# Kernel optimization log

Measured on AMD Instinct MI355X. Metric: run time of the kernel, lower is better.

The kernel has to match this reference:

```python
"""Hybrid decoder trunk: DEPTH layers of [adaLN-modulated RMSNorm -> parallel (dilated sliding-window attention | Mamba-2 SSD) branches merged by per-channel sigmoid gates -> output projection] and [adaLN-modulated RMSNorm -> SwiGLU FFN], then a final RMSNorm.

Inputs:  x (BATCH, SEQ, D_MODEL) float32, c (BATCH, D_MODEL) float32 conditioning vector, plus parameters.
Output:  (BATCH, SEQ, D_MODEL).
All token mixing is causal.
"""
import math
import jax, jax.numpy as jnp
from jax import lax
import numpy as np

D_MODEL = 2048
BATCH = 4
SEQ = 4096
DEPTH = 2

DILATED_GROUPS = ((128, 1), (512, 4), (2048, 16))
N_ATTN_GROUPS = len(DILATED_GROUPS)
HEADS_PER_GROUP = 4
HEAD_DIM = 128
N_ATTN_HEADS = N_ATTN_GROUPS * HEADS_PER_GROUP
QKV_W = N_ATTN_HEADS * HEAD_DIM
ATTN_OUT = HEADS_PER_GROUP * HEAD_DIM
REL_BUCKETS = 32
REL_MAX_DIST = 2048
D_INNER = 2 * D_MODEL
SSM_HEAD_DIM = 64
SSM_HEADS = D_INNER // SSM_HEAD_DIM
SSM_GROUPS = 8
D_STATE = 128
CONV_K = 4
CHUNK = 128
CONV_DIM = D_INNER + 2 * SSM_GROUPS * D_STATE
D_FF = ((8 * D_MODEL // 3 + 255) // 256) * 256
SPLITS = (QKV_W, QKV_W, QKV_W, D_INNER, CONV_DIM, SSM_HEADS, D_MODEL, D_MODEL)
N_IN = sum(SPLITS)
EPS = 1e-6


def rmsnorm(x, w):
    x32 = x.astype(jnp.float32)
    y = x32 * lax.rsqrt(jnp.mean(x32 * x32, axis=-1, keepdims=True) + EPS)
    return (y * w.astype(jnp.float32)).astype(x.dtype)


def t5_bucket(dist):
    """Unidirectional T5 bucket of a non-negative token distance."""
    exact = REL_BUCKETS // 2
    n = jnp.maximum(dist, 1).astype(jnp.float32)
    large = exact + (jnp.log(n / exact) / math.log(REL_MAX_DIST / exact)
                     * (REL_BUCKETS - exact)).astype(jnp.int32)
    large = jnp.minimum(large, REL_BUCKETS - 1)
    return jnp.where(dist < exact, dist, large)


def dilated_window_attention(q, k, v, bias_table, window, dilation):
    """Causal dilated sliding window: query t attends keys t - j*dilation, j = 0..window/dilation.
    Keys are gathered by stride (positions grouped by residue mod dilation), then a banded
    block pattern is swept over each residue subsequence.
    q, k, v: (B, S, Hg, Dh); bias_table: (REL_BUCKETS, Hg).
    Returns normalised output (B, S, Hg, Dh) and log softmax denominator (B, S, Hg)."""
    B, S, Hg, Dh = q.shape
    blk = window // dilation
    unit = blk * dilation
    Sp = -(-S // unit) * unit
    L = Sp // dilation
    nb = L // blk

    def to_blocks(t):
        t = jnp.pad(t, ((0, 0), (0, Sp - S), (0, 0), (0, 0)))
        t = t.reshape(B, L, dilation, Hg, Dh).transpose(0, 2, 1, 3, 4)
        return t.reshape(B, dilation, nb, blk, Hg, Dh)

    qb, kb, vb = to_blocks(q), to_blocks(k), to_blocks(v)

    def with_prev(t):
        prev = jnp.pad(t[:, :, :-1], ((0, 0), (0, 0), (1, 0), (0, 0), (0, 0), (0, 0)))
        return jnp.concatenate([prev, t], axis=3)

    kk, vv = with_prev(kb), with_prev(vb)
    logits = jnp.einsum('brnqhd,brnkhd->brnhqk', qb, kk).astype(jnp.float32) / math.sqrt(Dh)

    qi = jnp.arange(blk)[:, None]
    kj = jnp.arange(2 * blk)[None, :]
    steps = blk + qi - kj
    band = (steps >= 0) & (steps <= blk)
    first = (jnp.arange(nb) == 0)[:, None, None]
    valid = band[None] & ~(first & (kj < blk)[None])
    bucket = t5_bucket(jnp.clip(steps, 0, blk) * dilation)
    bias = bias_table[bucket].astype(jnp.float32).transpose(2, 0, 1)

    logits = jnp.where(valid[None, None, :, None], logits + bias[None, None, None], -jnp.inf)
    m = jnp.max(logits, axis=-1, keepdims=True)
    p = jnp.exp(logits - m)
    s = jnp.sum(p, axis=-1, keepdims=True)
    o = jnp.einsum('brnhqk,brnkhd->brnqhd', (p / s).astype(v.dtype), vv)
    lse = (m + jnp.log(s))[..., 0]

    o = o.reshape(B, dilation, L, Hg, Dh).transpose(0, 2, 1, 3, 4).reshape(B, Sp, Hg, Dh)[:, :S]
    lse = lse.transpose(0, 1, 2, 4, 3).reshape(B, dilation, L, Hg)
    lse = lse.transpose(0, 2, 1, 3).reshape(B, Sp, Hg)[:, :S]
    return o, lse


def ssd_chunked(xs, dt, A, Bm, Cm):
    """Mamba-2 SSD: h_t = exp(dt_t A) h_{t-1} + dt_t B_t x_t^T, y_t = C_t h_t, chunked form.
    xs: (B, S, H, P), dt: (B, S, H), A: (H,), Bm, Cm: (B, S, G, N). Returns (B, S, H, P) float32."""
    Bsz, S, H, P = xs.shape
    G, N = Bm.shape[2], Bm.shape[3]
    R = H // G
    nc = S // CHUNK
    f32 = jnp.float32
    x = xs.astype(f32).reshape(Bsz, nc, CHUNK, G, R, P)
    dtc = dt.astype(f32).reshape(Bsz, nc, CHUNK, G, R)
    Bc = Bm.astype(f32).reshape(Bsz, nc, CHUNK, G, N)
    Cc = Cm.astype(f32).reshape(Bsz, nc, CHUNK, G, N)
    acum = jnp.cumsum(dtc * A.astype(f32).reshape(G, R), axis=2)
    xdt = x * dtc[..., None]

    at = jnp.moveaxis(acum, 2, -1)
    seg = at[..., :, None] - at[..., None, :]
    tril = jnp.tril(jnp.ones((CHUNK, CHUNK), dtype=bool))
    Ldec = jnp.exp(jnp.where(tril, seg, -jnp.inf))
    cb = jnp.einsum('bclgn,bcsgn->bcgls', Cc, Bc)
    y_diag = jnp.einsum('bcgrls,bcsgrp->bclgrp', cb[:, :, :, None] * Ldec, xdt)

    decay_states = jnp.exp(acum[:, :, -1:] - acum)
    states = jnp.einsum('bclgn,bclgrp->bcgrpn', Bc, xdt * decay_states[..., None])
    chunk_decay = jnp.exp(acum[:, :, -1])

    def step(h, inp):
        st, dec = inp
        return h * dec[..., None, None] + st, h

    h0 = jnp.zeros_like(states[:, 0])
    _, prev = lax.scan(step, h0, (jnp.moveaxis(states, 1, 0), jnp.moveaxis(chunk_decay, 1, 0)))
    prev = jnp.moveaxis(prev, 0, 1)

    y_off = jnp.einsum('bclgn,bcgrpn,bclgr->bclgrp', Cc, prev, jnp.exp(acum))
    return (y_diag + y_off).reshape(Bsz, S, H, P)


def causal_depthwise_conv(u, w, b):
    S = u.shape[1]
    up = jnp.pad(u, ((0, 0), (CONV_K - 1, 0), (0, 0)))
    out = b
    for j in range(CONV_K):
        out = out + up[:, j:j + S] * w[j]
    return out


def mixer(h, rel_bias, w_in, conv_w, conv_b, dt_bias, a_log, d_skip, ssm_norm_w,
          w_attn_proj, w_ssm_proj, w_out):
    B, S, _ = h.shape
    proj = h @ w_in
    q, k, v, z, xbc, dt_raw, g_attn, g_ssm = jnp.split(
        proj, np.cumsum(SPLITS)[:-1].tolist(), axis=-1)

    q = q.reshape(B, S, N_ATTN_GROUPS, HEADS_PER_GROUP, HEAD_DIM)
    k = k.reshape(B, S, N_ATTN_GROUPS, HEADS_PER_GROUP, HEAD_DIM)
    v = v.reshape(B, S, N_ATTN_GROUPS, HEADS_PER_GROUP, HEAD_DIM)
    outs, lses = [], []
    for g, (window, dilation) in enumerate(DILATED_GROUPS):
        o, lse = dilated_window_attention(
            q[:, :, g], k[:, :, g], v[:, :, g],
            rel_bias[:, g * HEADS_PER_GROUP:(g + 1) * HEADS_PER_GROUP], window, dilation)
        outs.append(o)
        lses.append(lse)
    wts = jax.nn.softmax(jnp.stack(lses, axis=0), axis=0)
    attn = jnp.sum(wts[..., None] * jnp.stack(outs, axis=0).astype(jnp.float32), axis=0)
    attn = attn.astype(h.dtype).reshape(B, S, ATTN_OUT)

    xbc = jax.nn.silu(causal_depthwise_conv(xbc, conv_w, conv_b))
    xs, Bm, Cm = jnp.split(xbc, [D_INNER, D_INNER + SSM_GROUPS * D_STATE], axis=-1)
    xs = xs.reshape(B, S, SSM_HEADS, SSM_HEAD_DIM)
    dt = jax.nn.softplus(dt_raw.astype(jnp.float32) + dt_bias.astype(jnp.float32))
    A = -jnp.exp(a_log.astype(jnp.float32))
    y = ssd_chunked(xs, dt, A, Bm.reshape(B, S, SSM_GROUPS, D_STATE),
                    Cm.reshape(B, S, SSM_GROUPS, D_STATE))
    y = y + d_skip.astype(jnp.float32)[:, None] * xs.astype(jnp.float32)
    y = y.reshape(B, S, D_INNER) * jax.nn.silu(z.astype(jnp.float32))
    y = y.reshape(B, S, SSM_GROUPS, D_INNER // SSM_GROUPS)
    y = y * lax.rsqrt(jnp.mean(y * y, axis=-1, keepdims=True) + EPS)
    y = (y.reshape(B, S, D_INNER) * ssm_norm_w.astype(jnp.float32)).astype(h.dtype)

    merged = jax.nn.sigmoid(g_attn) * (attn @ w_attn_proj) + jax.nn.sigmoid(g_ssm) * (y @ w_ssm_proj)
    return merged @ w_out


def swiglu(h, w_ffn_in, w_ffn_out):
    hg, hu = jnp.split(h @ w_ffn_in, 2, axis=-1)
    return (jax.nn.silu(hg) * hu) @ w_ffn_out


def setup_inputs(seed: int = 0) -> dict:
    key = jax.random.key(seed)
    ks = jax.random.split(key, 24)
    f32 = jnp.float32

    def nrm(k, shape, s):
        return jax.random.normal(k, shape, f32) * s

    dt0 = jnp.exp(jax.random.uniform(ks[10], (DEPTH, SSM_HEADS), f32)
                  * (math.log(0.1) - math.log(0.001)) + math.log(0.001))
    return {
        "x": nrm(ks[0], (BATCH, SEQ, D_MODEL), 1.0),
        "c": nrm(ks[1], (BATCH, D_MODEL), 1.0),
        "rel_bias": nrm(ks[2], (REL_BUCKETS, N_ATTN_HEADS), 0.5),
        "norm1_w": 1.0 + nrm(ks[3], (DEPTH, D_MODEL), 0.05),
        "norm2_w": 1.0 + nrm(ks[4], (DEPTH, D_MODEL), 0.05),
        "w_mod": nrm(ks[5], (DEPTH, D_MODEL, 6 * D_MODEL), D_MODEL ** -0.5),
        "b_mod": nrm(ks[6], (DEPTH, 6 * D_MODEL), 0.01),
        "w_in": nrm(ks[7], (DEPTH, D_MODEL, N_IN), D_MODEL ** -0.5),
        "conv_w": nrm(ks[8], (DEPTH, CONV_K, CONV_DIM), CONV_K ** -0.5),
        "conv_b": nrm(ks[9], (DEPTH, CONV_DIM), 0.01),
        "dt_bias": dt0 + jnp.log(-jnp.expm1(-dt0)),
        "a_log": jnp.log(jax.random.uniform(ks[11], (DEPTH, SSM_HEADS), f32, 1.0, 16.0)),
        "d_skip": 1.0 + nrm(ks[12], (DEPTH, SSM_HEADS), 0.1),
        "ssm_norm_w": 1.0 + nrm(ks[13], (DEPTH, D_INNER), 0.05),
        "w_attn_proj": nrm(ks[14], (DEPTH, ATTN_OUT, D_MODEL), ATTN_OUT ** -0.5),
        "w_ssm_proj": nrm(ks[15], (DEPTH, D_INNER, D_MODEL), D_INNER ** -0.5),
        "w_out": nrm(ks[16], (DEPTH, D_MODEL, D_MODEL), D_MODEL ** -0.5),
        "w_ffn_in": nrm(ks[17], (DEPTH, D_MODEL, 2 * D_FF), D_MODEL ** -0.5),
        "w_ffn_out": nrm(ks[18], (DEPTH, D_FF, D_MODEL), D_FF ** -0.5),
        "final_norm_w": 1.0 + nrm(ks[19], (D_MODEL,), 0.05),
    }


def reference(x, c, rel_bias, norm1_w, norm2_w, w_mod, b_mod, w_in, conv_w, conv_b,
              dt_bias, a_log, d_skip, ssm_norm_w, w_attn_proj, w_ssm_proj, w_out,
              w_ffn_in, w_ffn_out, final_norm_w):
    c_act = jax.nn.silu(c)
    for l in range(DEPTH):
        mod = (c_act @ w_mod[l] + b_mod[l])[:, None, :]
        sh1, sc1, g1, sh2, sc2, g2 = jnp.split(mod, 6, axis=-1)
        h = rmsnorm(x, norm1_w[l]) * (1.0 + sc1) + sh1
        x = x + g1 * mixer(h, rel_bias, w_in[l], conv_w[l], conv_b[l], dt_bias[l], a_log[l],
                           d_skip[l], ssm_norm_w[l], w_attn_proj[l], w_ssm_proj[l], w_out[l])
        h = rmsnorm(x, norm2_w[l]) * (1.0 + sc2) + sh2
        x = x + g2 * swiglu(h, w_ffn_in[l], w_ffn_out[l])
    return rmsnorm(x, final_norm_w)
```

## Files before the change

kernel.hip:

```cpp
#include <hip/hip_runtime.h>
#include <hip/hip_cooperative_groups.h>
#include <cstdio>
#include <cstdint>
#include <cmath>
namespace cg = cooperative_groups;
namespace pg8 {
#define PG8_LAS __attribute__((address_space(3)))
typedef unsigned short bf16_t;
typedef short bf16x8 __attribute__((ext_vector_type(8)));
typedef float f32x4 __attribute__((ext_vector_type(4)));
typedef unsigned u32x4 __attribute__((ext_vector_type(4)));
constexpr int BM = 256, BK = 64, HALF = 128, HTB = HALF * BK * 2  , STAGE_BYTES = 8 * HTB, NXCD = 8, WGM = 8;

__host__ __device__ __forceinline__ int lds_byte(int r, int c) { const int st = (r >> 4) * 2 + (c >> 5), rr = r & 15, cc = c & 31, ob = rr * 64 + cc * 2; return st * 1024 + (ob ^ (((ob >> 9) & 1) << 5)); }
__host__ __device__ __forceinline__ void stage_rc(int b, int& R, int& C) { const int st = b / 1024, sb = b % 1024, swz = sb ^ (((sb >> 9) & 1) << 5); R = (st >> 1) * 16 + swz / 64; C = (st & 1) * 32 + (swz % 64) / 2; }
__host__ __device__ __forceinline__ int perm32(int rho) { const int n = rho >> 4, i = rho & 15; return 8 * (i >> 2) + 4 * n + (i & 3); }

struct Unit { int pm, pn; };
struct Gemm { const bf16_t* A; const bf16_t* Bt; int M, N, K, lda; };

struct StaticOrder {
    int nM, nN, nwg, G, c;
    __host__ __device__ void init(int M, int N, int G_, int c_) { nM = M / BM; nN = N / BM; nwg = nM * nN; G = G_; c = c_; }
    __host__ __device__ bool next(int i, Unit& u) const {
        const long L = (long)i * G + c; if (L >= nwg) return false;
        int wgid = (int)L; { const int q = nwg / NXCD, r = nwg % NXCD, xcd = wgid % NXCD, off = wgid / NXCD; wgid = (xcd < r ? xcd * (q + 1) : r * (q + 1) + (xcd - r) * q) + off; }
        const int nig = WGM * nN, gid = wgid / nig, fm = gid * WGM, gsz = (nM - fm) < WGM ? (nM - fm) : WGM;
        u.pm = fm + ((wgid % nig) % gsz); u.pn = (wgid % nig) / gsz; return true;
    }
    __device__ __forceinline__ void a_ready(const Unit&) const {}
    __device__ __forceinline__ void done(const Unit&) const {}
};

__device__ __forceinline__ unsigned cvt_pk_bf16(float lo, float hi) { unsigned r; asm volatile("v_cvt_pk_bf16_f32 %0, %1, %2" : "=v"(r) : "v"(lo), "v"(hi)); return r; }
__device__ __forceinline__ float bflo(unsigned u) { return __uint_as_float(u << 16); }
__device__ __forceinline__ float bfhi(unsigned u) { return __uint_as_float(u & 0xffff0000u); }
__device__ __forceinline__ float sigmoidf_(float x) { return __builtin_amdgcn_rcpf(1.f + __expf(-x)); }
__device__ __forceinline__ float siluf_(float x) { return x * __builtin_amdgcn_rcpf(1.f + __expf(-x)); }

constexpr int NPROJ = 19200;
struct EpiProj {
    static constexpr bool PERM = true, AFTER_DRAIN = false;
    bf16_t* O; float* DT;
    __device__ __forceinline__ void operator()(const f32x4 (&acc)[2][2][4][2], const Unit& u, int wr, int wc, int fr, int fq) const {
        const int row0 = u.pm * BM + wr * 64 + fr;
        if (u.pn == 74) {
            if (wc < 2) {
#pragma unroll
                for (int ai = 0; ai < 2; ++ai)
#pragma unroll
                    for (int m = 0; m < 4; ++m) { float* p = DT + (size_t)(row0 + ai * HALF + m * 16) * 64 + wc * 32 + 8 * fq;
                        *(f32x4*)p = acc[ai][0][m][0]; *(f32x4*)(p + 4) = acc[ai][0][m][1]; }
            }
            return;
        }
        const bool sg = u.pn >= 58, zs = u.pn >= 18 && u.pn < 34;
        const int col0 = u.pn * BM + wc * 32 + 8 * fq;
#pragma unroll
        for (int ai = 0; ai < 2; ++ai)
#pragma unroll
            for (int m = 0; m < 4; ++m) { bf16_t* rowp = O + (size_t)(row0 + ai * HALF + m * 16) * NPROJ + col0;
#pragma unroll
                for (int bj = 0; bj < 2; ++bj) { f32x4 v0 = acc[ai][bj][m][0], v1 = acc[ai][bj][m][1];
                    if (sg || zs) { f32x4 t0, t1;
#pragma unroll
                        for (int j = 0; j < 4; ++j) { t0[j] = __expf(-v0[j]); t1[j] = __expf(-v1[j]); }
#pragma unroll
                        for (int j = 0; j < 4; ++j) { t0[j] = __builtin_amdgcn_rcpf(1.f + t0[j]); t1[j] = __builtin_amdgcn_rcpf(1.f + t1[j]); }
                        if (sg) { v0 = t0; v1 = t1; } else { v0 = v0 * t0; v1 = v1 * t1; } }
                    u32x4 w; w.x = cvt_pk_bf16(v0[0], v0[1]); w.y = cvt_pk_bf16(v0[2], v0[3]); w.z = cvt_pk_bf16(v1[0], v1[1]); w.w = cvt_pk_bf16(v1[2], v1[3]);
                    *(u32x4*)(rowp + bj * HALF) = w; } }
    }
};
template <int MODE> struct EpiGate {
    static constexpr bool PERM = true, AFTER_DRAIN = false;
    bf16_t* O; int ldc; const bf16_t* G; int ldg;
    __device__ __forceinline__ void operator()(const f32x4 (&acc)[2][2][4][2], const Unit& u, int wr, int wc, int fr, int fq) const {
        const int row0 = u.pm * BM + wr * 64 + fr; const int col0 = u.pn * BM + wc * 32 + 8 * fq;
#pragma unroll
        for (int ai = 0; ai < 2; ++ai)
#pragma unroll
            for (int m = 0; m < 4; ++m) { const size_t row = (size_t)(row0 + ai * HALF + m * 16);
#pragma unroll
                for (int bj = 0; bj < 2; ++bj) { const int col = col0 + bj * HALF;
                    const u32x4 gv = *(const u32x4*)(G + row * ldg + col);
                    f32x4 v0 = acc[ai][bj][m][0], v1 = acc[ai][bj][m][1];
                    v0[0] *= bflo(gv.x); v0[1] *= bfhi(gv.x); v0[2] *= bflo(gv.y); v0[3] *= bfhi(gv.y);
                    v1[0] *= bflo(gv.z); v1[1] *= bfhi(gv.z); v1[2] *= bflo(gv.w); v1[3] *= bfhi(gv.w);
                    bf16_t* op = O + row * ldc + col;
                    if (MODE == 1) { const u32x4 ov = *(const u32x4*)op;
                        v0[0] += bflo(ov.x); v0[1] += bfhi(ov.x); v0[2] += bflo(ov.y); v0[3] += bfhi(ov.y);
                        v1[0] += bflo(ov.z); v1[1] += bfhi(ov.z); v1[2] += bflo(ov.w); v1[3] += bfhi(ov.w); }
                    u32x4 w; w.x = cvt_pk_bf16(v0[0], v0[1]); w.y = cvt_pk_bf16(v0[2], v0[3]); w.z = cvt_pk_bf16(v1[0], v1[1]); w.w = cvt_pk_bf16(v1[2], v1[3]);
                    *(u32x4*)op = w; } }
    }
};
struct EpiRes {
    static constexpr bool PERM = false, AFTER_DRAIN = false;
    const float* xin; float* out; const float* gate; int gstride;
    __device__ __forceinline__ void operator()(const f32x4 (&acc)[2][2][4][2], const Unit& u, int wr, int wc, int fr, int fq) const {
        const int row0 = u.pm * BM + wr * 64 + fr; const int col0 = u.pn * BM + wc * 32 + 4 * fq;
        const float* gp = gate + (size_t)(u.pm >> 4) * gstride + col0;
        f32x4 gv[2][2];
#pragma unroll
        for (int bj = 0; bj < 2; ++bj)
#pragma unroll
            for (int n = 0; n < 2; ++n) gv[bj][n] = *(const f32x4*)(gp + bj * HALF + n * 16);
#pragma unroll
        for (int ai = 0; ai < 2; ++ai)
#pragma unroll
            for (int m = 0; m < 4; ++m) { const size_t off = (size_t)(row0 + ai * HALF + m * 16) * 2048 + col0;
#pragma unroll
                for (int bj = 0; bj < 2; ++bj)
#pragma unroll
                    for (int n = 0; n < 2; ++n) { const f32x4 xv = *(const f32x4*)(xin + off + bj * HALF + n * 16);
                        *(f32x4*)(out + off + bj * HALF + n * 16) = xv + gv[bj][n] * acc[ai][bj][m][n]; } }
    }
};
struct EpiSwiglu {
    static constexpr bool PERM = true, AFTER_DRAIN = false;
    bf16_t* O; int ldc;
    __device__ __forceinline__ void operator()(const f32x4 (&acc)[2][2][4][2], const Unit& u, int wr, int wc, int fr, int fq) const {
        const int row0 = u.pm * BM + wr * 64 + fr; const int col0 = u.pn * HALF + wc * 32 + 8 * fq;
#pragma unroll
        for (int ai = 0; ai < 2; ++ai)
#pragma unroll
            for (int m = 0; m < 4; ++m) { bf16_t* op = O + (size_t)(row0 + ai * HALF + m * 16) * ldc + col0;
                f32x4 v0, v1;
#pragma unroll
                for (int j = 0; j < 4; ++j) { v0[j] = siluf_(acc[ai][0][m][0][j]) * acc[ai][1][m][0][j]; v1[j] = siluf_(acc[ai][0][m][1][j]) * acc[ai][1][m][1][j]; }
                u32x4 w; w.x = cvt_pk_bf16(v0[0], v0[1]); w.y = cvt_pk_bf16(v0[2], v0[3]); w.z = cvt_pk_bf16(v1[0], v1[1]); w.w = cvt_pk_bf16(v1[2], v1[3]);
                *(u32x4*)op = w; }
    }
};

template <class Epi, class Sched, bool ALIGN_EPI = false, bool SP2 = false>
__device__ __forceinline__ void gemm_phase(PG8_LAS unsigned char* lds, const Gemm g, const Sched& S, const Epi& E) {
    int tid = threadIdx.x; asm volatile("" : "+v"(tid)); const int wid = __builtin_amdgcn_readfirstlane(tid >> 6), lane = tid & 63, wr = wid >> 2, wc = wid & 3, fr = lane & 15, fq = lane >> 4;
    const int K = g.K, nt = K / BK;
    unsigned voffA[2], voffB[2];
#pragma unroll
    for (int i = 0; i < 2; ++i) { int R, C; stage_rc(tid * 16 + i * 8192, R, C); const int Rb = Epi::PERM ? ((R & ~31) + perm32(R & 31)) : R;
        voffA[i] = (unsigned)(R * g.lda + C) * 2u; voffB[i] = (unsigned)(Rb * K + C) * 2u; }
    const size_t kstep = (size_t)(BK * 2);
    const size_t hstepA = (size_t)HALF * g.lda * 2, hstepB = (size_t)HALF * K * 2;
    const size_t tstepA = 2 * hstepA, tstepB = 2 * hstepB;
    const unsigned ldsw = (unsigned)wid * 1024u;
    const int aoff = lds_byte(wr * 64 + fr, fq * 8), boff = lds_byte(wc * 32 + fr, fq * 8);
#define PG8_SA(b, h) (((b) * 2 + (h)) * HTB)
#define PG8_SB(b, h) ((4 + (b) * 2 + (h)) * HTB)
#define PG8_STAGE(bufoff, gbase, voff) do { _Pragma("unroll") for (int _i = 0; _i < 2; ++_i) \
        __builtin_amdgcn_global_load_lds((const unsigned*)((const char*)(gbase) + (voff)[_i]), (PG8_LAS unsigned*)(lds + (bufoff) + ldsw + _i * 8192), 16, 0, 0); } while (0)
#define PG8_LDA(dst, b, h) do { _Pragma("unroll") for (int m = 0; m < 4; ++m) _Pragma("unroll") for (int k = 0; k < 2; ++k) dst[m][k] = *(const PG8_LAS bf16x8*)(lds + PG8_SA(b, h) + aoff + m * 2048 + k * 1024); } while (0)
#define PG8_LDB(dst, b, h) do { _Pragma("unroll") for (int n = 0; n < 2; ++n) _Pragma("unroll") for (int k = 0; k < 2; ++k) dst[n][k] = *(const PG8_LAS bf16x8*)(lds + PG8_SB(b, h) + boff + n * 2048 + k * 1024); } while (0)
#define PG8_MMA(ai, bj, At, Bt) do { __builtin_amdgcn_s_setprio(1); _Pragma("unroll") for (int m = 0; m < 4; ++m) _Pragma("unroll") for (int n = 0; n < 2; ++n) _Pragma("unroll") for (int k = 0; k < 2; ++k) \
        acc[ai][bj][m][n] = __builtin_amdgcn_mfma_f32_16x16x32_bf16(Bt[n][k], At[m][k], acc[ai][bj][m][n], 0, 0, 0); __builtin_amdgcn_s_setprio(0); } while (0)
#define PG8_WAIT_V(n) asm volatile("s_waitcnt vmcnt(" #n ")" ::: "memory")
#define PG8_WAIT_L(n) asm volatile("s_waitcnt lgkmcnt(" #n ")" ::: "memory")
#define PG8_BAR __builtin_amdgcn_s_barrier()
#define PG8_SCHED __builtin_amdgcn_sched_barrier(0)
    Unit cur, nxt; int ui = 0;
    if (!S.next(0, cur)) return;
    f32x4 acc[2][2][4][2];
#pragma unroll
    for (int a = 0; a < 2; ++a)
#pragma unroll
        for (int b = 0; b < 2; ++b)
#pragma unroll
            for (int m = 0; m < 4; ++m)
#pragma unroll
                for (int n = 0; n < 2; ++n) acc[a][b][m][n] = (f32x4){0.f, 0.f, 0.f, 0.f};
    bf16x8 At[4][2], B0[2][2], B1[2][2];
    const char* cA = (const char*)g.A + (size_t)cur.pm * tstepA; const char* cB = (const char*)g.Bt + (size_t)cur.pn * tstepB;
    S.a_ready(cur);
    if constexpr (SP2) {
        PG8_STAGE(PG8_SB(0, 0), cB, voffB); PG8_STAGE(PG8_SB(0, 1), cB + hstepB, voffB); PG8_STAGE(PG8_SA(0, 0), cA, voffA); PG8_STAGE(PG8_SA(0, 1), cA + hstepA, voffA);
        if (wr == 1) PG8_BAR;
        PG8_WAIT_V(2); PG8_BAR;
        PG8_STAGE(PG8_SB(1, 0), cB + kstep, voffB); PG8_STAGE(PG8_SA(1, 0), cA + kstep, voffA); PG8_STAGE(PG8_SB(1, 1), cB + hstepB + kstep, voffB);
        PG8_WAIT_V(6); PG8_BAR;
    } else {
        PG8_STAGE(PG8_SB(0, 0), cB, voffB); PG8_STAGE(PG8_SA(0, 0), cA, voffA); PG8_STAGE(PG8_SB(0, 1), cB + hstepB, voffB); PG8_STAGE(PG8_SA(0, 1), cA + hstepA, voffA);
        if (wr == 1) PG8_BAR;
        PG8_WAIT_V(4); PG8_BAR;
        PG8_STAGE(PG8_SB(1, 0), cB + kstep, voffB); PG8_STAGE(PG8_SA(1, 0), cA + kstep, voffA); PG8_STAGE(PG8_SB(1, 1), cB + hstepB + kstep, voffB);
        PG8_WAIT_V(6); PG8_BAR;
    }
    for (;;) {
        const bool has_next = S.next(ui + 1, nxt);
        const char* nA = has_next ? (const char*)g.A + (size_t)nxt.pm * tstepA : cA; const char* nB = has_next ? (const char*)g.Bt + (size_t)nxt.pn * tstepB : cB;
        for (int t = 0; t < nt; t += 2) {
            const bool last = (t == nt - 2);
            const char* a1 = cA + (size_t)(t + 1) * kstep;
            const char* a2 = last ? nA : cA + (size_t)(t + 2) * kstep; const char* b2 = last ? nB : cB + (size_t)(t + 2) * kstep;
            const char* a3 = a2 + kstep; const char* b3 = b2 + kstep;
            if (last && has_next) S.a_ready(nxt);
            if constexpr (SP2) {
            PG8_LDB(B0, 0, 0); PG8_LDB(B1, 0, 1); PG8_SCHED; PG8_LDA(At, 0, 0); PG8_STAGE(PG8_SA(1, 1), a1 + hstepA, voffA);
            PG8_WAIT_V(8); PG8_WAIT_L(0); PG8_BAR; PG8_MMA(0, 0, At, B0); PG8_MMA(0, 1, At, B1); PG8_BAR; PG8_SCHED;
            PG8_LDA(At, 0, 1); PG8_STAGE(PG8_SB(0, 0), b2, voffB); PG8_STAGE(PG8_SB(0, 1), b2 + hstepB, voffB); PG8_STAGE(PG8_SA(0, 0), a2, voffA);
            PG8_WAIT_V(8); PG8_WAIT_L(0); PG8_BAR; PG8_MMA(1, 0, At, B0); PG8_MMA(1, 1, At, B1); PG8_BAR; PG8_SCHED;
            PG8_LDB(B0, 1, 0); PG8_LDB(B1, 1, 1); PG8_SCHED; PG8_LDA(At, 1, 0); PG8_STAGE(PG8_SA(0, 1), a2 + hstepA, voffA);
            PG8_WAIT_V(8); PG8_WAIT_L(0); PG8_BAR; PG8_MMA(0, 0, At, B0); PG8_MMA(0, 1, At, B1); PG8_BAR; PG8_SCHED;
            PG8_LDA(At, 1, 1); PG8_STAGE(PG8_SB(1, 0), b3, voffB); PG8_STAGE(PG8_SB(1, 1), b3 + hstepB, voffB); PG8_STAGE(PG8_SA(1, 0), a3, voffA);
            PG8_WAIT_V(8); PG8_WAIT_L(0); PG8_BAR; PG8_MMA(1, 0, At, B0); PG8_MMA(1, 1, At, B1); PG8_BAR; PG8_SCHED;
            } else {
            PG8_LDB(B0, 0, 0); PG8_SCHED; PG8_LDA(At, 0, 0); PG8_STAGE(PG8_SA(1, 1), a1 + hstepA, voffA);
            PG8_WAIT_L(8); PG8_BAR; PG8_WAIT_L(0); PG8_MMA(0, 0, At, B0); PG8_BAR; PG8_SCHED;
            PG8_LDB(B1, 0, 1); PG8_STAGE(PG8_SB(0, 0), b2, voffB);
            PG8_BAR; PG8_WAIT_L(0); PG8_MMA(0, 1, At, B1); PG8_BAR;
            PG8_LDA(At, 0, 1); PG8_STAGE(PG8_SA(0, 0), a2, voffA);
            PG8_BAR; PG8_WAIT_L(0); PG8_MMA(1, 0, At, B0); PG8_BAR; PG8_SCHED;
            PG8_STAGE(PG8_SB(0, 1), b2 + hstepB, voffB);
            PG8_WAIT_V(6); PG8_BAR; PG8_MMA(1, 1, At, B1); PG8_BAR;
            PG8_LDB(B0, 1, 0); PG8_SCHED; PG8_LDA(At, 1, 0); PG8_STAGE(PG8_SA(0, 1), a2 + hstepA, voffA);
            PG8_WAIT_L(8); PG8_BAR; PG8_WAIT_L(0); PG8_MMA(0, 0, At, B0); PG8_BAR; PG8_SCHED;
            PG8_LDB(B1, 1, 1); PG8_STAGE(PG8_SB(1, 0), b3, voffB);
            PG8_BAR; PG8_WAIT_L(0); PG8_MMA(0, 1, At, B1); PG8_BAR;
            PG8_LDA(At, 1, 1); PG8_STAGE(PG8_SA(1, 0), a3, voffA);
            PG8_BAR; PG8_WAIT_L(0); PG8_MMA(1, 0, At, B0); PG8_BAR; PG8_SCHED;
            PG8_STAGE(PG8_SB(1, 1), b3 + hstepB, voffB);
            PG8_WAIT_V(6); PG8_BAR; PG8_MMA(1, 1, At, B1); PG8_BAR;
            }
        }
        if constexpr (ALIGN_EPI) { if (wr == 0) PG8_BAR; }
        if constexpr (!Epi::AFTER_DRAIN) { E(acc, cur, wr, wc, fr, fq); S.done(cur); }
        if (!has_next) break;
#pragma unroll
        for (int a = 0; a < 2; ++a)
#pragma unroll
            for (int b = 0; b < 2; ++b)
#pragma unroll
                for (int m = 0; m < 4; ++m)
#pragma unroll
                    for (int n = 0; n < 2; ++n) acc[a][b][m][n] = (f32x4){0.f, 0.f, 0.f, 0.f};
        cur = nxt; cA = nA; cB = nB; ++ui;
        if constexpr (ALIGN_EPI) { if (wr == 1) PG8_BAR; }
    }
    PG8_WAIT_V(0);
    if constexpr (!ALIGN_EPI) { if (wr == 0) PG8_BAR; }
    PG8_BAR;
    if constexpr (Epi::AFTER_DRAIN) { E.fused(acc, cur, wr, wc, fr, fq, lds, wid, lane); S.done(cur); }
#undef PG8_SA
#undef PG8_SB
#undef PG8_STAGE
#undef PG8_LDA
#undef PG8_LDB
#undef PG8_MMA
#undef PG8_WAIT_V
#undef PG8_WAIT_L
#undef PG8_BAR
#undef PG8_SCHED
}
}
#define LAS __attribute__((address_space(3)))
typedef unsigned short bf16_t;
typedef short bf16x8 __attribute__((ext_vector_type(8)));
typedef short s16x4 __attribute__((ext_vector_type(4)));
typedef float f32x4 __attribute__((ext_vector_type(4)));
typedef unsigned u32x4 __attribute__((ext_vector_type(4)));
typedef unsigned u32x2 __attribute__((ext_vector_type(2)));
using pg8::cvt_pk_bf16; using pg8::bflo; using pg8::bfhi; using pg8::siluf_;

constexpr int D_MODEL = 2048, SEQ = 4096, M_TOK = 16384;
constexpr int NPROJ = pg8::NPROJ;
constexpr int N_IN = 19008, D_FF = 5632;
constexpr int COL_Q = 0, COL_K = 1536, COL_V = 3072, COL_Z = 4608, COL_XBC = 8704, COL_GA = 14848, COL_GS = 16896;
constexpr int NPHASE = 22;

constexpr size_t MiB = 1u << 20;
constexpr size_t WS_CTL = 0, CTL_ZERO_BYTES = 1 * MiB;
constexpr size_t WS_MOD = 65536;
constexpr size_t WS_LSE = 1 * MiB;
constexpr size_t WS_DT = 2 * MiB;
constexpr size_t WS_W = 8 * MiB;
constexpr size_t WO_IN = 0, WO_A = 78643200, WO_S = 80740352, WO_O = 97517568, WO_FI = 105906176, WO_FO = 152043520, WL_BYTES = 175112192;
constexpr size_t WS_H = WS_W + 2 * WL_BYTES;
constexpr size_t WS_PROJ = WS_H + (size_t)M_TOK * 2048 * 2;
constexpr size_t WS_END = WS_PROJ + (size_t)M_TOK * NPROJ * 2;
constexpr int LDS_BYTES = 147456;

struct Args { const float* in[20]; float* out; unsigned char* ws; int ph_lo, ph_hi; };

__device__ __forceinline__ float wave_sum(float v) {
#pragma unroll
    for (int o = 1; o < 64; o <<= 1) v += __shfl_xor(v, o);
    return v;
}
__device__ __forceinline__ float wave_incl_scan(float v, int lane) {
#pragma unroll
    for (int o = 1; o < 64; o <<= 1) { const float t = __shfl_up(v, o); if (lane >= o) v += t; }
    return v;
}
typedef short v4i16_t __attribute__((ext_vector_type(4)));
__device__ __forceinline__ s16x4 ldtr(LAS unsigned char* p) { return __builtin_bit_cast(s16x4, __builtin_amdgcn_ds_read_tr16_b64_v4i16((LAS v4i16_t*)p)); }
__device__ __forceinline__ bf16x8 cat8(s16x4 lo, s16x4 hi) { return (bf16x8){lo[0], lo[1], lo[2], lo[3], hi[0], hi[1], hi[2], hi[3]}; }
__device__ __forceinline__ f32x4 mfma16(bf16x8 a, bf16x8 b, f32x4 c) { return __builtin_amdgcn_mfma_f32_16x16x32_bf16(a, b, c, 0, 0, 0); }
#define LDS_WAIT() asm volatile("s_waitcnt lgkmcnt(0)" ::: "memory")

__device__ __forceinline__ void tr_item(const float* W, int Nsrc, bf16_t* WT, int K, int k0, int s0, int n0, LAS float* scr, int lane) {
    const int c = lane & 7;
    if (s0 < 0) {
#pragma unroll
        for (int j = 0; j < 4; ++j) { const int n = (lane >> 3) + 8 * j; *(u32x4*)(WT + (size_t)(n0 + n) * K + k0 + 8 * c) = (u32x4){0u, 0u, 0u, 0u}; }
        return;
    }
    { const float* wp = W + (size_t)(k0 + (lane >> 5)) * Nsrc + s0 + (lane & 31); float v[32];
#pragma unroll
        for (int i = 0; i < 32; ++i) v[i] = wp[(size_t)(2 * i) * Nsrc];
#pragma unroll
        for (int i = 0; i < 32; ++i) scr[(2 * i + (lane >> 5)) * 33 + (lane & 31)] = v[i]; }
    LDS_WAIT();
#pragma unroll
    for (int j = 0; j < 4; ++j) { const int n = (lane >> 3) + 8 * j; const LAS float* s = scr + (8 * c) * 33 + n;
        u32x4 o; o.x = cvt_pk_bf16(s[0 * 33], s[1 * 33]); o.y = cvt_pk_bf16(s[2 * 33], s[3 * 33]); o.z = cvt_pk_bf16(s[4 * 33], s[5 * 33]); o.w = cvt_pk_bf16(s[6 * 33], s[7 * 33]);
        *(u32x4*)(WT + (size_t)(n0 + n) * K + k0 + 8 * c) = o; }
    LDS_WAIT();
}

__device__ __forceinline__ void phase_prep(const Args& a, LAS unsigned char* lds, int tid, int lane, int wave, int bx, int G) {
    float* MOD = (float*)(a.ws + WS_MOD);
    const float* cin = a.in[1]; const float* w_mod = a.in[5]; const float* b_mod = a.in[6];
    LAS f32x4* red = (LAS f32x4*)lds;
    for (int it = bx; it < 256; it += G) {
        const int l = it >> 7, c96 = it & 127;
        const int par = lane >= 24 ? 1 : 0, cl = lane - 24 * par; const bool act = lane < 48;
        const float* Wm = w_mod + (size_t)l * 2048 * 12288 + c96 * 96 + (act ? cl : 0) * 4;
        const int k0 = wave * 256 + par;
        f32x4 acc0 = {0.f, 0.f, 0.f, 0.f}, acc1 = acc0, acc2 = acc0, acc3 = acc0;
#pragma unroll 8
        for (int kk = 0; kk < 128; ++kk) { const int k = k0 + 2 * kk; const f32x4 wv = *(const f32x4*)(Wm + (size_t)k * 12288);
            acc0 += siluf_(cin[k]) * wv; acc1 += siluf_(cin[2048 + k]) * wv; acc2 += siluf_(cin[4096 + k]) * wv; acc3 += siluf_(cin[6144 + k]) * wv; }
        if (act) { LAS f32x4* rp = red + ((wave * 2 + par) * 4) * 24 + cl; rp[0] = acc0; rp[24] = acc1; rp[48] = acc2; rp[72] = acc3; }
        __syncthreads();
        if (tid < 384) { const int b = tid / 96, ci = tid % 96; float s = b_mod[l * 12288 + c96 * 96 + ci];
#pragma unroll
            for (int w = 0; w < 16; ++w) s += ((const LAS float*)lds)[((w * 4 + b) * 24 + (ci >> 2)) * 4 + (ci & 3)];
            MOD[(size_t)(l * 4 + b) * 12288 + c96 * 96 + ci] = s; }
        __syncthreads();
    }
    LAS float* scr = (LAS float*)(lds + wave * 8704);
    const int gw = bx * 8 + wave, NGW = G * 8;
    constexpr int IPL = 19200 + 512 + 4096 + 2048 + 11264 + 5632;
    for (int it = gw; it < 2 * IPL; it += NGW) {
        const int l = it / IPL; int r = it % IPL;
        unsigned char* wb = a.ws + WS_W + (size_t)l * WL_BYTES;
        if (r < 19200) { const int kb = r / 600, nb = r % 600, n0 = nb * 32;
            const int s0 = n0 < 14848 ? n0 : (n0 < 18944 ? n0 + 64 : (n0 < 19008 ? 14848 + (n0 - 18944) : -1));
            tr_item(a.in[7] + (size_t)l * 2048 * N_IN, N_IN, (bf16_t*)(wb + WO_IN), 2048, kb * 64, s0, n0, scr, lane); continue; }
        r -= 19200;
        if (r < 512) { const int kb = r >> 6, nb = r & 63; tr_item(a.in[14] + (size_t)l * 512 * 2048, 2048, (bf16_t*)(wb + WO_A), 512, kb * 64, nb * 32, nb * 32, scr, lane); continue; }
        r -= 512;
        if (r < 4096) { const int kb = r >> 6, nb = r & 63; tr_item(a.in[15] + (size_t)l * 4096 * 2048, 2048, (bf16_t*)(wb + WO_S), 4096, kb * 64, nb * 32, nb * 32, scr, lane); continue; }
        r -= 4096;
        if (r < 2048) { const int kb = r >> 6, nb = r & 63; tr_item(a.in[16] + (size_t)l * 2048 * 2048, 2048, (bf16_t*)(wb + WO_O), 2048, kb * 64, nb * 32, nb * 32, scr, lane); continue; }
        r -= 2048;
        if (r < 11264) { const int kb = r / 352, nb = r % 352, n0 = nb * 32, t = n0 >> 8, j = n0 & 255;
            const int s0 = j < 128 ? 128 * t + j : D_FF + 128 * t + (j - 128);
            tr_item(a.in[17] + (size_t)l * 2048 * 2 * D_FF, 2 * D_FF, (bf16_t*)(wb + WO_FI), 2048, kb * 64, s0, n0, scr, lane); continue; }
        r -= 11264;
        { const int kb = r >> 6, nb = r & 63; tr_item(a.in[18] + (size_t)l * D_FF * 2048, 2048, (bf16_t*)(wb + WO_FO), D_FF, kb * 64, nb * 32, nb * 32, scr, lane); }
    }
}

template <bool FINAL>
__device__ __forceinline__ void phase_norm(const float* x, const float* w, const float* sc, const float* sh, bf16_t* H, float* outf, int lane, int gw, int NGW) {
    for (int blk = gw; blk < M_TOK / 8; blk += NGW) {
        const int m0 = blk * 8, b = m0 >> 12;
        f32x4 A[8], B[8];
#pragma unroll
        for (int j = 0; j < 8; ++j) { const int col = 4 * (lane + 64 * j); A[j] = *(const f32x4*)(w + col);
            if (!FINAL) { const f32x4 scv = *(const f32x4*)(sc + (size_t)b * 12288 + col); A[j] = A[j] * (1.0f + scv); B[j] = *(const f32x4*)(sh + (size_t)b * 12288 + col); } }
        f32x4 v[8], nx[8];
        { const f32x4* xr = (const f32x4*)(x + (size_t)m0 * 2048) + lane;
#pragma unroll
            for (int j = 0; j < 8; ++j) nx[j] = xr[64 * j]; }
#pragma unroll 1
        for (int r = 0; r < 8; ++r) { const int m = m0 + r;
#pragma unroll
            for (int j = 0; j < 8; ++j) v[j] = nx[j];
            if (r + 1 < 8) { const f32x4* xr = (const f32x4*)(x + (size_t)(m + 1) * 2048) + lane;
#pragma unroll
                for (int j = 0; j < 8; ++j) nx[j] = xr[64 * j]; }
            float ss = 0.f;
#pragma unroll
            for (int j = 0; j < 8; ++j) ss += (v[j].x * v[j].x + v[j].y * v[j].y) + (v[j].z * v[j].z + v[j].w * v[j].w);
            ss = wave_sum(ss);
            const float rstd = 1.0f / sqrtf(ss * (1.0f / 2048.0f) + 1e-6f);
#pragma unroll
            for (int j = 0; j < 8; ++j) { const int col = 4 * (lane + 64 * j);
                if (FINAL) { *(f32x4*)(outf + (size_t)m * 2048 + col) = v[j] * rstd * A[j]; }
                else { const f32x4 o = v[j] * rstd * A[j] + B[j];
                    u32x2 pk; pk.x = cvt_pk_bf16(o.x, o.y); pk.y = cvt_pk_bf16(o.z, o.w);
                    *(u32x2*)(H + (size_t)m * 2048 + col) = pk; } }
        }
    }
}

__device__ __forceinline__ void att_decode(int u, int& g, int& b, int& hh, int& d, int& r, int& n) {
    g = u >> 9; const int rem = u & 511; b = rem >> 7; hh = (rem >> 5) & 3; const int bi = rem & 31;
    d = g == 0 ? 1 : (g == 1 ? 4 : 16); const int nb = 32 / d; r = bi / nb; n = bi % nb;
}
__device__ __forceinline__ void phase_attn(bf16_t* P, float* LSE, const float* rel_bias, LAS unsigned char* lds, int bx, int G, int tid_) {
    int tid = tid_; asm volatile("" : "+v"(tid)); const int lane = tid & 63, wave = __builtin_amdgcn_readfirstlane(tid >> 6);
    constexpr int RS = 272;
    LAS unsigned char* Ks = lds; LAS unsigned char* Vs = lds + 256 * RS; LAS float* biasT = (LAS float*)(lds + 2 * 256 * RS);
    const int l15 = lane & 15, q4 = lane >> 4, qi = 16 * wave + l15;
    int u = bx; if (u >= 1536) return;
    u32x4 kr[8], vr[8]; bf16x8 Qn[4];
#define ATT_LOAD(uu) do { int g_, b_, hh_, d_, r_, n_; att_decode((uu), g_, b_, hh_, d_, r_, n_); const int colq_ = g_ * 512 + hh_ * 128; \
        _Pragma("unroll") for (int i = 0; i < 8; ++i) { const int idx = tid + 512 * i, key = idx >> 4, ch = idx & 15; const int si = (n_ - 1) * 128 + key; \
            kr[i] = (u32x4){0u, 0u, 0u, 0u}; vr[i] = (u32x4){0u, 0u, 0u, 0u}; \
            if (n_ > 0 || i >= 4) { const bf16_t* rp = P + (size_t)(b_ * SEQ + si * d_ + r_) * NPROJ + colq_ + ch * 8; kr[i] = *(const u32x4*)(rp + COL_K); vr[i] = *(const u32x4*)(rp + COL_V); } } \
        { const bf16_t* qp_ = P + (size_t)(b_ * SEQ + (n_ * 128 + qi) * d_ + r_) * NPROJ + colq_; \
          _Pragma("unroll") for (int ks = 0; ks < 4; ++ks) Qn[ks] = *(const bf16x8*)(qp_ + 32 * ks + 8 * q4); } } while (0)
    ATT_LOAD(u);
    for (;;) {
        int g, b, hh, d, r, n; att_decode(u, g, b, hh, d, r, n);
        const int colq = g * 512 + hh * 128;
#pragma unroll
        for (int i = 0; i < 8; ++i) { const int idx = tid + 512 * i, key = idx >> 4, ch = idx & 15;
            *(LAS u32x4*)(Ks + key * RS + ch * 16) = kr[i]; *(LAS u32x4*)(Vs + key * RS + ch * 16) = vr[i]; }
        if (tid < 160) { const int steps = tid - 15; float bv = -INFINITY;
            if (steps >= 0 && steps <= 128) { const int dist = steps * d; int bk;
                if (dist < 16) bk = dist; else { const int lg = 16 + (int)(logf((float)dist / 16.0f) / 4.852030263919617f * 16.0f); bk = lg < 31 ? lg : 31; }
                bv = rel_bias[bk * 12 + g * 4 + hh]; }
            biasT[tid] = bv; }
        bf16x8 Qf[4];
#pragma unroll
        for (int ks = 0; ks < 4; ++ks) Qf[ks] = Qn[ks];
        __syncthreads();
        const int un = u + G;
        if (un < 1536) ATT_LOAD(un);
        const size_t tq = (size_t)(b * SEQ + (n * 128 + qi) * d + r);
        bf16_t* qp = P + tq * NPROJ + colq;
        f32x4 S[9];
        LAS unsigned char* kbase = Ks + (16 * wave + l15) * RS + q4 * 16;
#pragma unroll
        for (int tt = 0; tt < 9; ++tt) { S[tt] = (f32x4){0.f, 0.f, 0.f, 0.f};
#pragma unroll
            for (int ks = 0; ks < 4; ++ks) { const bf16x8 Kf = *(const LAS bf16x8*)(kbase + tt * 16 * RS + ks * 64); S[tt] = mfma16(Kf, Qf[ks], S[tt]); } }
        __builtin_amdgcn_sched_barrier(0);
        const float scale = 0.08838834764831845f;
        float mx = -INFINITY;
        {
            const LAS float* bp = biasT + (143 + l15 - 4 * q4);
#pragma unroll
            for (int tt = 0; tt < 9; ++tt)
#pragma unroll
                for (int e = 0; e < 4; ++e) S[tt][e] = S[tt][e] * scale + bp[-(16 * tt + e)];
            if (n == 0) {
#pragma unroll
                for (int tt = 0; tt < 9; ++tt)
#pragma unroll
                    for (int e = 0; e < 4; ++e) { if (wave + tt < 8) S[tt][e] = -INFINITY; }
            }
#pragma unroll
            for (int tt = 0; tt < 9; ++tt)
#pragma unroll
                for (int e = 0; e < 4; ++e) mx = fmaxf(mx, S[tt][e]);
        }
        mx = fmaxf(mx, __shfl_xor(mx, 16)); mx = fmaxf(mx, __shfl_xor(mx, 32));
        float sum = 0.f;
#pragma unroll
        for (int tt = 0; tt < 9; ++tt)
#pragma unroll
            for (int e = 0; e < 4; ++e) { const float p = __expf(S[tt][e] - mx); S[tt][e] = p; sum += p; }
        sum += __shfl_xor(sum, 16); sum += __shfl_xor(sum, 32);
        bf16x8 Pf[5];
#pragma unroll
        for (int kk = 0; kk < 5; ++kk) { u32x4 w; w.x = cvt_pk_bf16(S[2 * kk][0], S[2 * kk][1]); w.y = cvt_pk_bf16(S[2 * kk][2], S[2 * kk][3]);
            if (kk < 4) { w.z = cvt_pk_bf16(S[2 * kk + 1][0], S[2 * kk + 1][1]); w.w = cvt_pk_bf16(S[2 * kk + 1][2], S[2 * kk + 1][3]); } else { w.z = 0u; w.w = 0u; }
            Pf[kk] = __builtin_bit_cast(bf16x8, w); }
        const float inv = 1.0f / sum;
        LAS unsigned char* vbase = Vs + (16 * wave + 4 * q4 + (l15 >> 2)) * RS + (l15 & 3) * 8;
        bf16_t* op = qp + 4 * q4;
#pragma unroll
        for (int dt = 0; dt < 8; ++dt) { f32x4 o = {0.f, 0.f, 0.f, 0.f};
#pragma unroll
            for (int kk = 0; kk < 5; ++kk) {
                const s16x4 lo = ldtr(vbase + (32 * kk) * RS + dt * 32);
                s16x4 hi = {0, 0, 0, 0};
                if (kk < 4) hi = ldtr(vbase + (32 * kk + 16) * RS + dt * 32);
                o = mfma16(cat8(lo, hi), Pf[kk], o); }
            u32x2 pk; pk.x = cvt_pk_bf16(o[0] * inv, o[1] * inv); pk.y = cvt_pk_bf16(o[2] * inv, o[3] * inv);
            *(u32x2*)(op + 16 * dt) = pk;
            __builtin_amdgcn_sched_barrier(0); }
        if (q4 == 0) LSE[tq * 12 + g * 4 + hh] = mx + logf(sum);
        __syncthreads();
        if (un >= 1536) break;
        u = un;
    }
#undef ATT_LOAD
}

__device__ __forceinline__ void phase_convbc(const bf16_t* P, bf16_t* HBC, const float* conv_w, const float* conv_b, int tid, int bx, int G) {
    const int chunk = tid & 255, rh = tid >> 8, col = 4096 + chunk * 8;
    float cw[4][8], cbias[8];
#pragma unroll
    for (int e = 0; e < 8; ++e) { cbias[e] = conv_b[col + e];
#pragma unroll
        for (int j = 0; j < 4; ++j) cw[j][e] = conv_w[j * 6144 + col + e]; }
    for (int it = bx; it < M_TOK / 32; it += G) {
        const int r0 = it * 32 + rh * 16; const bool halo = (r0 & (SEQ - 1)) != 0;
        const bf16_t* src = P + (size_t)r0 * NPROJ + COL_XBC + col;
        u32x4 raw[19];
#pragma unroll
        for (int i = 0; i < 19; ++i) { raw[i] = (u32x4){0u, 0u, 0u, 0u}; if (i >= 3 || halo) raw[i] = *(const u32x4*)(src + (ptrdiff_t)(i - 3) * NPROJ); }
#pragma unroll
        for (int rr = 0; rr < 16; ++rr) { float o[8];
#pragma unroll
            for (int e = 0; e < 8; ++e) o[e] = cbias[e];
#pragma unroll
            for (int j = 0; j < 4; ++j) { const u32x4 rv = raw[rr + j];
                o[0] += bflo(rv.x) * cw[j][0]; o[1] += bfhi(rv.x) * cw[j][1]; o[2] += bflo(rv.y) * cw[j][2]; o[3] += bfhi(rv.y) * cw[j][3];
                o[4] += bflo(rv.z) * cw[j][4]; o[5] += bfhi(rv.z) * cw[j][5]; o[6] += bflo(rv.w) * cw[j][6]; o[7] += bfhi(rv.w) * cw[j][7]; }
#pragma unroll
            for (int e = 0; e < 8; ++e) o[e] = siluf_(o[e]);
            u32x4 w; w.x = cvt_pk_bf16(o[0], o[1]); w.y = cvt_pk_bf16(o[2], o[3]); w.z = cvt_pk_bf16(o[4], o[5]); w.w = cvt_pk_bf16(o[6], o[7]);
            *(u32x4*)(HBC + (size_t)(r0 + rr) * 2048 + chunk * 8) = w; }
    }
}

template <int VAR>
__device__ __forceinline__ void ssd_unit(bf16_t* P, const bf16_t* HBC, const float* DT, const float* conv_w, const float* conv_b, float dtb, float Aneg, float Dk,
                                         LAS unsigned char* lds, int b, int hd, int tid_, int lane_, int wave_) {
    int tid = tid_; asm volatile("" : "+v"(tid)); const int lane = tid & 63, wave = __builtin_amdgcn_readfirstlane(tid >> 6);
    constexpr int XS = 144, BS = 272;
    LAS unsigned char* Xs = lds; LAS unsigned char* Xw = lds + 18432; LAS unsigned char* Bm = lds + 36864; LAS unsigned char* Cm = lds + 71680; LAS unsigned char* Hs = lds + 106496;
    LAS float* scal = (LAS float*)(lds + 123904);
    const int g = hd >> 3, l15 = lane & 15, q4 = lane >> 4;
    const int xch = tid & 7, xr0 = (tid >> 3) * 2;
    const int xcol = hd * 64 + xch * 8;
    const int bcch = tid & 31, bcrow = tid >> 5;
    const int bccol = bcch < 16 ? g * 128 + bcch * 8 : 1024 + g * 128 + (bcch - 16) * 8;
    LAS unsigned char* bcdst = (bcch < 16 ? Bm + bcch * 16 : Cm + (bcch - 16) * 16) + bcrow * BS;
    LAS float* cwt = (LAS float*)(lds + 126976);
    if (tid < 320) { const int j = tid >> 6, cc = tid & 63; cwt[tid] = j < 4 ? conv_w[j * 6144 + hd * 64 + cc] : conv_b[hd * 64 + cc]; }
    for (int i = tid; i < 17408 / 16; i += 512) *(LAS u32x4*)(Hs + i * 16) = (u32x4){0u, 0u, 0u, 0u};
    f32x4 hacc[4];
#pragma unroll
    for (int pt = 0; pt < 4; ++pt) hacc[pt] = (f32x4){0.f, 0.f, 0.f, 0.f};
    u32x4 xraw[5], bcraw[8]; float dr0 = 0.f, dr1 = 0.f;
#define SSD_LOADS(c_) do { const int tok0_ = b * SEQ + (c_) * 128; \
        _Pragma("unroll") for (int i = 0; i < 5; ++i) { xraw[i] = (u32x4){0u, 0u, 0u, 0u}; \
            if (i >= 3 || (c_) > 0 || xr0 + i >= 3) xraw[i] = *(const u32x4*)(P + (size_t)(tok0_ + xr0 - 3 + i) * NPROJ + COL_XBC + xcol); } \
        if (wave == 0) { dr0 = DT[(size_t)(tok0_ + lane) * 64 + hd]; dr1 = DT[(size_t)(tok0_ + 64 + lane) * 64 + hd]; } } while (0)
#define SSD_LOADS_BC(c_) do { const int tok0_ = b * SEQ + (c_) * 128; \
        _Pragma("unroll") for (int i = 0; i < 8; ++i) bcraw[i] = *(const u32x4*)(HBC + (size_t)(tok0_ + bcrow + 16 * i) * 2048 + bccol); } while (0)
#define SSD_SCAN(par_) do { LAS float* dtv_ = scal + (par_) * 128; LAS float* acum_ = scal + 256 + (par_) * 128; LAS float* wl_ = scal + 512 + (par_) * 128; \
        const float x0 = dr0 + dtb, x1 = dr1 + dtb; \
        const float dt0 = x0 > 20.f ? x0 : log1pf(expf(x0)), dt1 = x1 > 20.f ? x1 : log1pf(expf(x1)); \
        const float s0 = wave_incl_scan(dt0 * Aneg, lane); const float tot0 = __shfl(s0, 63); \
        const float s1 = wave_incl_scan(dt1 * Aneg, lane) + tot0; const float tot = __shfl(s1, 63); \
        dtv_[lane] = dt0; dtv_[64 + lane] = dt1; acum_[lane] = s0 * 1.4426950408889634f; acum_[64 + lane] = s1 * 1.4426950408889634f;     \
        wl_[lane] = dt0 * __expf(tot - s0); wl_[64 + lane] = dt1 * __expf(tot - s1); } while (0)
    SSD_LOADS(0); SSD_LOADS_BC(0);
    if (wave == 0) SSD_SCAN(0);
    __syncthreads();
    for (int c = 0; c < 32; ++c) {
        const int par = c & 1;
        LAS float* dtv = scal + par * 128; LAS float* acum = scal + 256 + par * 128; LAS float* wl = scal + 512 + par * 128;
        const int tok0 = b * SEQ + c * 128;
        f32x4 o2[2][2];
        { const f32x4 ba = *(const LAS f32x4*)(cwt + 256 + xch * 8), bb = *(const LAS f32x4*)(cwt + 256 + xch * 8 + 4); o2[0][0] = ba; o2[0][1] = bb; o2[1][0] = ba; o2[1][1] = bb; }
#pragma unroll
        for (int j = 0; j < 4; ++j) { const f32x4 wa = *(const LAS f32x4*)(cwt + j * 64 + xch * 8), wb = *(const LAS f32x4*)(cwt + j * 64 + xch * 8 + 4);
#pragma unroll
            for (int rr = 0; rr < 2; ++rr) { const u32x4 rv = xraw[rr + j];
                o2[rr][0] += (f32x4){bflo(rv.x), bfhi(rv.x), bflo(rv.y), bfhi(rv.y)} * wa; o2[rr][1] += (f32x4){bflo(rv.z), bfhi(rv.z), bflo(rv.w), bfhi(rv.w)} * wb; } }
        { f32x4 t[2][2];
#pragma unroll
            for (int rr = 0; rr < 2; ++rr)
#pragma unroll
                for (int hq = 0; hq < 2; ++hq)
                    { const f32x4 ta = o2[rr][hq] * -1.4426950408889634f;
#pragma unroll
                      for (int e = 0; e < 4; ++e) t[rr][hq][e] = __builtin_amdgcn_exp2f(ta[e]); }
#pragma unroll
            for (int rr = 0; rr < 2; ++rr)
#pragma unroll
                for (int hq = 0; hq < 2; ++hq)
                    { const f32x4 tb = t[rr][hq] + 1.0f;
#pragma unroll
                      for (int e = 0; e < 4; ++e) t[rr][hq][e] = __builtin_amdgcn_rcpf(tb[e]); }
#pragma unroll
            for (int rr = 0; rr < 2; ++rr)
#pragma unroll
                for (int hq = 0; hq < 2; ++hq) o2[rr][hq] = o2[rr][hq] * t[rr][hq]; }
#pragma unroll
        for (int rr = 0; rr < 2; ++rr) { const f32x4 oa = o2[rr][0], ob = o2[rr][1];
            u32x4 w; w.x = cvt_pk_bf16(oa[0], oa[1]); w.y = cvt_pk_bf16(oa[2], oa[3]); w.z = cvt_pk_bf16(ob[0], ob[1]); w.w = cvt_pk_bf16(ob[2], ob[3]);
            *(LAS u32x4*)(Xs + (xr0 + rr) * XS + xch * 16) = w;
            const float f = wl[xr0 + rr]; const f32x4 pa = oa * f, pb = ob * f;
            w.x = cvt_pk_bf16(pa[0], pa[1]); w.y = cvt_pk_bf16(pa[2], pa[3]); w.z = cvt_pk_bf16(pb[0], pb[1]); w.w = cvt_pk_bf16(pb[2], pb[3]);
            *(LAS u32x4*)(Xw + (xr0 + rr) * XS + xch * 16) = w; }
#pragma unroll
        for (int i = 0; i < 8; ++i) *(LAS u32x4*)(bcdst + 16 * i * BS) = bcraw[i];
        __syncthreads();
        if (c + 1 < 32 && !(VAR & 2)) SSD_LOADS(c + 1);
        {
            const int lt = wave < 4 ? wave : 11 - wave;
            const int l = 16 * lt + l15; const float acl = acum[l];
            const size_t token = (size_t)(tok0 + l);
            bf16_t* zp = P + token * NPROJ + COL_Z + hd * 64 + 4 * q4;
            u32x2 zv[4];
#pragma unroll
            for (int pt = 0; pt < 4; ++pt) { zv[pt] = (u32x2){0x3f803f80u, 0x3f803f80u}; if (!(VAR & 1)) zv[pt] = *(const u32x2*)(zp + 16 * pt); }
            f32x4 Y[4];
#pragma unroll
            for (int pt = 0; pt < 4; ++pt) Y[pt] = (f32x4){0.f, 0.f, 0.f, 0.f};
            bf16x8 Cf[4];
            LAS unsigned char* cbase = Cm + l * BS + q4 * 16;
#pragma unroll
            for (int ks = 0; ks < 4; ++ks) Cf[ks] = *(const LAS bf16x8*)(cbase + ks * 64);
            LAS unsigned char* hbase = Hs + l15 * BS + q4 * 16;
#pragma unroll
            for (int pt = 0; pt < 4; ++pt)
#pragma unroll
                for (int ks = 0; ks < 4; ++ks) { const bf16x8 Hf = *(const LAS bf16x8*)(hbase + pt * 16 * BS + ks * 64); Y[pt] = mfma16(Hf, Cf[ks], Y[pt]); }
            const float eal = __builtin_amdgcn_exp2f(acl);
#pragma unroll
            for (int pt = 0; pt < 4; ++pt) Y[pt] *= eal;
            f32x4 Gt[8];
            f32x4 penv;
#pragma unroll
            for (int e = 0; e < 4; ++e) penv[e] = (4 * q4 + e <= l15) ? 0.f : 1e30f;
            LAS unsigned char* bbase = Bm + l15 * BS + q4 * 16;
#pragma unroll
            for (int st = 0; st < 8; ++st) { Gt[st] = (f32x4){0.f, 0.f, 0.f, 0.f};
                if (st <= lt) {
#pragma unroll
                    for (int ks = 0; ks < 4; ++ks) { const bf16x8 Bf = *(const LAS bf16x8*)(bbase + st * 16 * BS + ks * 64); Gt[st] = mfma16(Bf, Cf[ks], Gt[st]); }
                    const f32x4 as = *(const LAS f32x4*)(acum + 16 * st + 4 * q4), ds = *(const LAS f32x4*)(dtv + 16 * st + 4 * q4);
#pragma unroll
                    for (int e = 0; e < 1; ++e) { const float flagf = (st == lt) ? 1.0f : 0.0f;
                        const f32x4 dv = (acl - as) - penv * flagf;
                        f32x4 fv; fv[0] = __builtin_amdgcn_exp2f(dv[0]); fv[1] = __builtin_amdgcn_exp2f(dv[1]); fv[2] = __builtin_amdgcn_exp2f(dv[2]); fv[3] = __builtin_amdgcn_exp2f(dv[3]);
                        Gt[st] = Gt[st] * (fv * ds); }
                } }
            LAS unsigned char* xbase = Xs + (4 * q4 + (l15 >> 2)) * XS + (l15 & 3) * 8;
#pragma unroll
            for (int kk = 0; kk < 4; ++kk) {
                if (2 * kk <= lt) {
                    u32x4 w; w.x = cvt_pk_bf16(Gt[2 * kk][0], Gt[2 * kk][1]); w.y = cvt_pk_bf16(Gt[2 * kk][2], Gt[2 * kk][3]);
                    w.z = cvt_pk_bf16(Gt[2 * kk + 1][0], Gt[2 * kk + 1][1]); w.w = cvt_pk_bf16(Gt[2 * kk + 1][2], Gt[2 * kk + 1][3]);
                    const bf16x8 Pf = __builtin_bit_cast(bf16x8, w);
#pragma unroll
                    for (int pt = 0; pt < 4; ++pt) {
                        const s16x4 xlo = ldtr(xbase + (32 * kk) * XS + pt * 32);
                        const s16x4 xhi = ldtr(xbase + (32 * kk + 16) * XS + pt * 32);
                        Y[pt] = mfma16(cat8(xlo, xhi), Pf, Y[pt]); }
                } }
            if (c + 1 < 32 && !(VAR & 2)) SSD_LOADS_BC(c + 1);
#pragma unroll
            for (int pt = 0; pt < 4; ++pt) { const int p0 = 16 * pt + 4 * q4;
                const u32x2 xv = *(const LAS u32x2*)(Xs + l * XS + p0 * 2);
                const f32x4 xf = {bflo(xv.x), bfhi(xv.x), bflo(xv.y), bfhi(xv.y)}, zf = {bflo(zv[pt].x), bfhi(zv[pt].x), bflo(zv[pt].y), bfhi(zv[pt].y)};
                const f32x4 yv = (Y[pt] + Dk * xf) * zf;
                u32x2 pk; pk.x = cvt_pk_bf16(yv[0], yv[1]); pk.y = cvt_pk_bf16(yv[2], yv[3]); if (!(VAR & 1)) *(u32x2*)(zp + 16 * pt) = pk; else asm volatile("" :: "v"(pk.x), "v"(pk.y)); }
            const float et = __builtin_amdgcn_exp2f(acum[127]);
#pragma unroll
            for (int pt = 0; pt < 4; ++pt) hacc[pt] *= et;
            LAS unsigned char* btbase = Bm + (4 * q4 + (l15 >> 2)) * BS + (16 * wave + 4 * (l15 & 3)) * 2;
            LAS unsigned char* xwbase = Xw + (4 * q4 + (l15 >> 2)) * XS + (l15 & 3) * 8;
#pragma unroll
            for (int kk = 0; kk < 4; ++kk) {
                const s16x4 blo = ldtr(btbase + (32 * kk) * BS);
                const s16x4 bhi = ldtr(btbase + (32 * kk + 16) * BS);
                const bf16x8 Bf = cat8(blo, bhi);
#pragma unroll
                for (int pt = 0; pt < 4; ++pt) {
                    const s16x4 xlo = ldtr(xwbase + (32 * kk) * XS + pt * 32);
                    const s16x4 xhi = ldtr(xwbase + (32 * kk + 16) * XS + pt * 32);
                    hacc[pt] = mfma16(Bf, cat8(xlo, xhi), hacc[pt]); }
            }
        }
        if (wave == 0 && c + 1 < 32) SSD_SCAN(par ^ 1);
        __syncthreads();
#pragma unroll
        for (int pt = 0; pt < 4; ++pt) { u32x2 pk; pk.x = cvt_pk_bf16(hacc[pt][0], hacc[pt][1]); pk.y = cvt_pk_bf16(hacc[pt][2], hacc[pt][3]);
            *(LAS u32x2*)(Hs + (16 * pt + l15) * BS + (16 * wave + 4 * q4) * 2) = pk; }
    }
#undef SSD_LOADS
#undef SSD_LOADS_BC
#undef SSD_SCAN
    __syncthreads();
}

__device__ __forceinline__ void phase_attn_merge(bf16_t* P, const float* LSE, int lane, int gw, int NGW) {
    const int hh = lane >> 4, dd = (lane & 15) * 8;
#pragma unroll 2
    for (int m = gw; m < M_TOK; m += NGW) {
        bf16_t* op = P + (size_t)m * NPROJ + hh * 128 + dd;
        const float l0 = LSE[(size_t)m * 12 + hh], l1 = LSE[(size_t)m * 12 + 4 + hh], l2 = LSE[(size_t)m * 12 + 8 + hh];
        const u32x4 o0 = *(const u32x4*)op, o1 = *(const u32x4*)(op + 512), o2 = *(const u32x4*)(op + 1024);
        const float mx = fmaxf(l0, fmaxf(l1, l2)); float w0 = __expf(l0 - mx), w1 = __expf(l1 - mx), w2 = __expf(l2 - mx);
        const float inv = 1.0f / (w0 + w1 + w2); w0 *= inv; w1 *= inv; w2 *= inv;
        u32x4 w;
        w.x = cvt_pk_bf16(w0 * bflo(o0.x) + w1 * bflo(o1.x) + w2 * bflo(o2.x), w0 * bfhi(o0.x) + w1 * bfhi(o1.x) + w2 * bfhi(o2.x));
        w.y = cvt_pk_bf16(w0 * bflo(o0.y) + w1 * bflo(o1.y) + w2 * bflo(o2.y), w0 * bfhi(o0.y) + w1 * bfhi(o1.y) + w2 * bfhi(o2.y));
        w.z = cvt_pk_bf16(w0 * bflo(o0.z) + w1 * bflo(o1.z) + w2 * bflo(o2.z), w0 * bfhi(o0.z) + w1 * bfhi(o1.z) + w2 * bfhi(o2.z));
        w.w = cvt_pk_bf16(w0 * bflo(o0.w) + w1 * bflo(o1.w) + w2 * bflo(o2.w), w0 * bfhi(o0.w) + w1 * bfhi(o1.w) + w2 * bfhi(o2.w));
        *(u32x4*)op = w;
    }
}
__device__ __forceinline__ void phase_merge(bf16_t* P, const float* LSE, const float* nw, int lane, int gw, int NGW) {
    f32x4 wa[8], wb[8];
#pragma unroll
    for (int gg = 0; gg < 8; ++gg) { wa[gg] = *(const f32x4*)(nw + gg * 512 + lane * 8); wb[gg] = *(const f32x4*)(nw + gg * 512 + lane * 8 + 4); }
    for (int m = gw; m < M_TOK; m += NGW) {
        bf16_t* rp = P + (size_t)m * NPROJ;
        u32x4 yv[8];
#pragma unroll
        for (int gg = 0; gg < 8; ++gg) yv[gg] = *(const u32x4*)(rp + COL_Z + gg * 512 + lane * 8);
        float ss[8];
#pragma unroll
        for (int gg = 0; gg < 8; ++gg) { const u32x4 v = yv[gg];
            ss[gg] = (bflo(v.x) * bflo(v.x) + bfhi(v.x) * bfhi(v.x)) + (bflo(v.y) * bflo(v.y) + bfhi(v.y) * bfhi(v.y)) + (bflo(v.z) * bflo(v.z) + bfhi(v.z) * bfhi(v.z)) + (bflo(v.w) * bflo(v.w) + bfhi(v.w) * bfhi(v.w)); }
#pragma unroll
        for (int o = 1; o < 64; o <<= 1) {
#pragma unroll
            for (int gg = 0; gg < 8; ++gg) ss[gg] += __shfl_xor(ss[gg], o); }
#pragma unroll
        for (int gg = 0; gg < 8; ++gg) { const u32x4 v = yv[gg];
            const float rs = 1.0f / sqrtf(ss[gg] * (1.0f / 512.0f) + 1e-6f);
            u32x4 w; w.x = cvt_pk_bf16(bflo(v.x) * rs * wa[gg].x, bfhi(v.x) * rs * wa[gg].y); w.y = cvt_pk_bf16(bflo(v.y) * rs * wa[gg].z, bfhi(v.y) * rs * wa[gg].w);
            w.z = cvt_pk_bf16(bflo(v.z) * rs * wb[gg].x, bfhi(v.z) * rs * wb[gg].y); w.w = cvt_pk_bf16(bflo(v.w) * rs * wb[gg].z, bfhi(v.w) * rs * wb[gg].w);
            *(u32x4*)(rp + COL_Z + gg * 512 + lane * 8) = w; }
    }
}

#define GAS __attribute__((address_space(1)))
#define XB_TMO      128
#define XB_XCNT(j)  (256  + 64 * (j))
#define XB_XSUB(j)  (1280 + 64 * (j))
#define XB_XGEN(j)  (2304 + 64 * (j))
#define XB_TOP      3328
#define XB_TOPGEN   3392
#define XCD_BAR_WORDS 3456
#define XB_SPIN_CAP (1u << 18)

__device__ __forceinline__ unsigned xb_ld(unsigned* p)              { return __hip_atomic_load(p, __ATOMIC_RELAXED, __HIP_MEMORY_SCOPE_AGENT); }
__device__ __forceinline__ unsigned xb_add(unsigned* p, unsigned v) { return __hip_atomic_fetch_add(p, v, __ATOMIC_RELAXED, __HIP_MEMORY_SCOPE_AGENT); }
__device__ __forceinline__ unsigned xb_xcc_id() { return (unsigned)__builtin_amdgcn_s_getreg((3 << 11) | 20) & 0xFu; }
#define XB_SPIN(cond, bar) do { unsigned _sp = 0; while (cond) { __builtin_amdgcn_s_sleep(1); \
    if ((++_sp & 255u) == 0u) { if (xb_ld(&(bar)[XB_TMO])) break; if (_sp > XB_SPIN_CAP) { atomicAdd(&(bar)[XB_TMO], 1u); break; } } } } while (0)

struct XcdBarrier {
    unsigned* bar; unsigned x;
    volatile LAS unsigned* st;
};

__device__ __forceinline__ XcdBarrier xcd_barrier_post(unsigned* bar, volatile LAS unsigned* st) {
    XcdBarrier b; b.bar = bar; b.x = xb_xcc_id(); b.st = st;
    if (threadIdx.x == 0) (void)xb_add(&bar[XB_XCNT(b.x)], 1u);
    return b;
}
__device__ __forceinline__ void xcd_barrier_complete(unsigned* bar, unsigned x, unsigned& nloc, unsigned& nx) {
    const unsigned G = gridDim.x * gridDim.y * gridDim.z;
    unsigned sum, cnt, mine, sp = 0u;
    for (;;) {
        sum = 0u; cnt = 0u; mine = 0u;
#pragma unroll
        for (unsigned j = 0; j < 16; ++j) { const unsigned c = xb_ld(&bar[XB_XCNT(j)]); sum += c; cnt += (c > 0u) ? 1u : 0u; mine = (j == x) ? c : mine; }
        if (sum == G) break;
        __builtin_amdgcn_s_sleep(1);
        if ((++sp & 255u) == 0u) { if (xb_ld(&bar[XB_TMO])) break; if (sp > XB_SPIN_CAP) { atomicAdd(&bar[XB_TMO], 1u); break; } }
    }
    nloc = mine > 0u ? mine : 1u; nx = cnt > 0u ? cnt : 1u;
}

__device__ __forceinline__ void xcd_barrier(const XcdBarrier& b) {
    asm volatile("s_waitcnt vmcnt(0)" ::: "memory");
    __syncthreads();
    if (threadIdx.x == 0) {
        unsigned* bar = b.bar;
        __builtin_amdgcn_s_waitcnt(0);
        unsigned nloc = b.st[0], nx = b.st[1];
        if (nloc == 0u) { xcd_barrier_complete(bar, b.x, nloc, nx); b.st[0] = nloc; b.st[1] = nx; }
        const unsigned old = xb_add(&bar[XB_XSUB(b.x)], 1u);
        const unsigned gen = old / nloc;
        if (old + 1u == (gen + 1u) * nloc) {
            __builtin_amdgcn_fence(__ATOMIC_RELEASE, "agent");
            asm volatile("s_waitcnt vmcnt(0)" ::: "memory");
            const unsigned og = xb_add(&bar[XB_TOP], 1u);
            const unsigned tg = og / nx;
            if (og + 1u == (tg + 1u) * nx) xb_add(&bar[XB_TOPGEN], 1u);
            else XB_SPIN(xb_ld(&bar[XB_TOPGEN]) == tg, bar);
            __builtin_amdgcn_fence(__ATOMIC_ACQUIRE, "agent");
            xb_add(&bar[XB_XGEN(b.x)], 1u);
            asm volatile("s_waitcnt vmcnt(0)" ::: "memory");
        } else {
            XB_SPIN(xb_ld(&bar[XB_XGEN(b.x)]) == gen, bar);
            __builtin_amdgcn_fence(__ATOMIC_ACQUIRE, "agent");
            asm volatile("s_waitcnt vmcnt(0)" ::: "memory");
        }
    }
    __syncthreads();
}

#ifndef PROBE_MODE
#define PROBE_MODE 0
#endif
#ifndef PROBE_VAR
#define PROBE_VAR 0
#endif
#ifndef MK_SINGLE
#define MK_SINGLE 1
#endif
__global__ void __launch_bounds__(512, 2) fwd_kernel(Args a) {
    extern __shared__ __attribute__((aligned(16))) unsigned char lds_raw[];
    LAS unsigned char* lds = (LAS unsigned char*)lds_raw;
    cg::grid_group grid = cg::this_grid();
    const int bx = blockIdx.x, G = gridDim.x, NGW = G * 8;
    const int lo = a.ph_lo, hi = a.ph_hi;
    volatile LAS unsigned* MISC = (volatile LAS unsigned*)(lds + LDS_BYTES - 64);
    if (threadIdx.x < 16) MISC[threadIdx.x] = 0u;
    __syncthreads();
    const XcdBarrier xbar = xcd_barrier_post((unsigned*)(a.ws + WS_CTL), MISC);
#define PH_IDS int tid = threadIdx.x; asm volatile("" : "+v"(tid)); const int lane = tid & 63, wave = __builtin_amdgcn_readfirstlane(tid >> 6), gw = bx * 8 + wave; (void)lane; (void)gw
    unsigned char* ws = a.ws;
    float* MOD = (float*)(ws + WS_MOD); float* LSE = (float*)(ws + WS_LSE); float* DT = (float*)(ws + WS_DT);
    bf16_t* H = (bf16_t*)(ws + WS_H); bf16_t* P = (bf16_t*)(ws + WS_PROJ);
    float* out = a.out;
#define IN(k) (lo <= (k) && (k) < hi)
#define SEAM(k) do { if (IN(k) && IN((k) + 1)) xcd_barrier(xbar); } while (0)
    if (lo < -1000) grid.sync();
    if (IN(0)) { PH_IDS; phase_prep(a, lds, tid, lane, wave, bx, G); }
    SEAM(0);
#if PROBE_MODE == 5
    if (IN(0) && IN(1)) { { PH_IDS; phase_prep(a, lds, tid, lane, wave, bx, G); } grid.sync(); }
#endif
#pragma unroll 1
    for (int l = 0; l < 2; ++l) {
        const int pb = 1 + 10 * l;
        const float* mod = MOD + (size_t)l * 4 * 12288;
        unsigned char* wb = ws + WS_W + (size_t)l * WL_BYTES;
        const float* xin = (l == 0) ? a.in[0] : out;
        if (IN(pb + 0)) { PH_IDS; phase_norm<false>(xin, a.in[3] + l * 2048, mod + 2048, mod, H, nullptr, lane, gw, NGW); }
        SEAM(pb + 0);
#if PROBE_MODE == 6
        if (IN(pb + 0) && IN(pb + 1)) { { PH_IDS; phase_norm<false>(xin, a.in[3] + l * 2048, mod + 2048, mod, H, nullptr, lane, gw, NGW); } grid.sync(); }
#endif
        if (IN(pb + 1)) { pg8::Gemm g{H, (const bf16_t*)(wb + WO_IN), M_TOK, NPROJ, 2048, 2048}; pg8::StaticOrder S; S.init(M_TOK, NPROJ, G, bx);
            pg8::EpiProj E{P, DT}; pg8::gemm_phase<pg8::EpiProj, pg8::StaticOrder, true, true>(lds, g, S, E); }
        SEAM(pb + 1);
        if (IN(pb + 2)) { PH_IDS;
            phase_attn(P, LSE, a.in[2], lds, bx, G, tid);
            phase_convbc(P, H, a.in[8] + (size_t)l * 4 * 6144, a.in[9] + (size_t)l * 6144, tid, bx, G);
        }
        SEAM(pb + 2);
        if (IN(pb + 3)) { PH_IDS;
            for (int u = bx; u < 256; u += G) {
                const int xcd = u & 7, slot = u >> 3, gb = xcd * 4 + (slot >> 3), b = gb >> 3, hd = (gb & 7) * 8 + (slot & 7);
                ssd_unit<0>(P, H, DT, a.in[8] + (size_t)l * 4 * 6144, a.in[9] + (size_t)l * 6144, a.in[10][l * 64 + hd], -expf(a.in[11][l * 64 + hd]), a.in[12][l * 64 + hd], lds, b, hd, tid, lane, wave); }
            phase_attn_merge(P, LSE, lane, gw, NGW);
        }
        SEAM(pb + 3);
        if (IN(pb + 4)) { PH_IDS; phase_merge(P, LSE, a.in[13] + (size_t)l * 4096, lane, gw, NGW); }
        SEAM(pb + 4);
        if (IN(pb + 5)) {
            { pg8::Gemm g{P + COL_Q, (const bf16_t*)(wb + WO_A), M_TOK, 2048, 512, NPROJ}; pg8::StaticOrder S; S.init(M_TOK, 2048, G, bx);
              pg8::EpiGate<0> E{H, 2048, P + COL_GA, NPROJ}; pg8::gemm_phase<pg8::EpiGate<0>, pg8::StaticOrder, true, true>(lds, g, S, E); }
            { pg8::Gemm g{P + COL_Z, (const bf16_t*)(wb + WO_S), M_TOK, 2048, 4096, NPROJ}; pg8::StaticOrder S; S.init(M_TOK, 2048, G, bx);
              pg8::EpiGate<1> E{H, 2048, P + COL_GS, NPROJ}; pg8::gemm_phase<pg8::EpiGate<1>, pg8::StaticOrder, true, true>(lds, g, S, E); }
        }
        SEAM(pb + 5);
#if PROBE_MODE > 0
        if (IN(pb + 5) && IN(pb + 6)) { PH_IDS;
#if PROBE_MODE == 1
            phase_attn(P, LSE, a.in[2], lds, bx, G, tid);
#elif PROBE_MODE == 2
            for (int u = bx; u < 256; u += G) {
                const int xcd = u & 7, slot = u >> 3, gb = xcd * 4 + (slot >> 3), b = gb >> 3, hd = (gb & 7) * 8 + (slot & 7);
                ssd_unit<PROBE_VAR>(P, H, DT, a.in[8] + (size_t)l * 4 * 6144, a.in[9] + (size_t)l * 6144, a.in[10][l * 64 + hd], -expf(a.in[11][l * 64 + hd]), a.in[12][l * 64 + hd], lds, b, hd, tid, lane, wave); }
#elif PROBE_MODE == 3
            phase_merge(P, LSE, a.in[13] + (size_t)l * 4096, lane, gw, NGW);
#elif PROBE_MODE == 4
            phase_convbc(P, P + (size_t)200000000, a.in[8] + (size_t)l * 4 * 6144, a.in[9] + (size_t)l * 6144, tid, bx, G);
#endif
            grid.sync(); }
#endif
        if (IN(pb + 6)) { pg8::Gemm g{H, (const bf16_t*)(wb + WO_O), M_TOK, 2048, 2048, 2048}; pg8::StaticOrder S; S.init(M_TOK, 2048, G, bx);
            pg8::EpiRes E{xin, out, mod + 4096, 12288}; pg8::gemm_phase<pg8::EpiRes, pg8::StaticOrder, true, true>(lds, g, S, E); }
        SEAM(pb + 6);
        if (IN(pb + 7)) { PH_IDS; phase_norm<false>(out, a.in[4] + l * 2048, mod + 8192, mod + 6144, H, nullptr, lane, gw, NGW); }
        SEAM(pb + 7);
        if (IN(pb + 8)) { pg8::Gemm g{H, (const bf16_t*)(wb + WO_FI), M_TOK, 2 * D_FF, 2048, 2048}; pg8::StaticOrder S; S.init(M_TOK, 2 * D_FF, G, bx);
            pg8::EpiSwiglu E{P, D_FF}; pg8::gemm_phase<pg8::EpiSwiglu, pg8::StaticOrder, true, true>(lds, g, S, E); }
        SEAM(pb + 8);
        if (IN(pb + 9)) { pg8::Gemm g{P, (const bf16_t*)(wb + WO_FO), M_TOK, 2048, D_FF, D_FF}; pg8::StaticOrder S; S.init(M_TOK, 2048, G, bx);
            pg8::EpiRes E{out, out, mod + 10240, 12288}; pg8::gemm_phase<pg8::EpiRes, pg8::StaticOrder, true, true>(lds, g, S, E); }
        SEAM(pb + 9);
    }
#if PROBE_MODE == 7
    if (IN(20) && IN(21)) { for (int i = 0; i < 20; ++i) grid.sync(); }
#endif
    if (IN(21)) { PH_IDS; phase_norm<true>(out, a.in[19], nullptr, nullptr, nullptr, out, lane, gw, NGW); }
#undef IN
#undef SEAM
}

extern "C" void kernel_launch(void* const* d_in, const int* in_sizes, int n_in, void* d_out, int out_size, void* d_ws, size_t ws_size, hipStream_t stream) {
    static int grid = 0;
    if (grid == 0) {
        if (n_in != 20 || out_size != M_TOK * D_MODEL || ws_size < WS_END + MiB) { fprintf(stderr, "kernel_launch: unexpected shapes (n_in %d out %d ws %zu need %zu)\n", n_in, out_size, ws_size, (size_t)WS_END); grid = -1; return; }
        int dev = 0, cus = 0, per_cu = 0;
        (void)hipGetDevice(&dev); (void)hipDeviceGetAttribute(&cus, hipDeviceAttributeMultiprocessorCount, dev);
        if (hipFuncSetAttribute((const void*)fwd_kernel, hipFuncAttributeMaxDynamicSharedMemorySize, LDS_BYTES) != hipSuccess) { fprintf(stderr, "kernel_launch: hipFuncSetAttribute failed\n"); grid = -1; return; }
        if (hipOccupancyMaxActiveBlocksPerMultiprocessor(&per_cu, (const void*)fwd_kernel, 512, LDS_BYTES) != hipSuccess || per_cu < 1) { fprintf(stderr, "kernel_launch: occupancy query gave %d\n", per_cu); per_cu = 1; }
        (void)hipGetLastError();
        grid = cus * 1;
        if (grid <= 0) grid = 256;
    }
    if (grid < 0) return;
    (void)hipMemsetAsync((char*)d_ws + WS_CTL, 0, 16384, stream);
    Args a{};
    for (int i = 0; i < 20; ++i) a.in[i] = (const float*)d_in[i];
    a.out = (float*)d_out; a.ws = (unsigned char*)d_ws;
    void* args[] = {&a};
#if MK_SINGLE
    a.ph_lo = 0; a.ph_hi = NPHASE;
    hipError_t e = hipLaunchCooperativeKernel((const void*)fwd_kernel, dim3(grid), dim3(512), args, LDS_BYTES, stream);
    if (e != hipSuccess) fprintf(stderr, "cooperative launch failed: %s (grid %d)\n", hipGetErrorString(e), grid);
#else
    for (int ph = 0; ph < NPHASE; ++ph) { a.ph_lo = ph; a.ph_hi = ph + 1;
        hipError_t e = hipLaunchCooperativeKernel((const void*)fwd_kernel, dim3(grid), dim3(512), args, LDS_BYTES, stream);
        if (e != hipSuccess) { fprintf(stderr, "cooperative launch %d failed: %s (grid %d)\n", ph, hipGetErrorString(e), grid); break; } }
#endif
}
```

Baseline: 6.163 ms.

## Use DPP/permlane wave reductions, cut register pressure, add disabled side-transpose path

Wave reductions move from shfl_xor to DPP row ops plus permlane16/32 swaps, the attention softmax max and sum use permlane swaps, and the scan uses ds_bpermute with readlane for the totals. Thread and lane ids are rebuilt from a wave index plus mbcnt, and workspace pointers are recomputed per phase, which aims to cut live VGPRs and SGPRs in the persistent kernel. Sched barriers are added in the SSD loop. A path that overlaps the layer-1 weight transpose with the layer-0 SSD phase is added but switched off by a constant false flag, so it only adds code size.

```diff
diff --git a/kernel.hip b/kernel.hip
--- a/kernel.hip
+++ b/kernel.hip
@@ -10,6 +10,7 @@
 typedef short bf16x8 __attribute__((ext_vector_type(8)));
 typedef float f32x4 __attribute__((ext_vector_type(4)));
 typedef unsigned u32x4 __attribute__((ext_vector_type(4)));
+__device__ __forceinline__ int lane_id_mbcnt() { int l; asm volatile("v_mbcnt_lo_u32_b32 %0, -1, 0\n\tv_mbcnt_hi_u32_b32 %0, -1, %0" : "=v"(l)); return l; }
 constexpr int BM = 256, BK = 64, HALF = 128, HTB = HALF * BK * 2  , STAGE_BYTES = 8 * HTB, NXCD = 8, WGM = 8;
 
 __host__ __device__ __forceinline__ int lds_byte(int r, int c) { const int st = (r >> 4) * 2 + (c >> 5), rr = r & 15, cc = c & 31, ob = rr * 64 + cc * 2; return st * 1024 + (ob ^ (((ob >> 9) & 1) << 5)); }
@@ -135,8 +136,8 @@
 };
 
 template <class Epi, class Sched, bool ALIGN_EPI = false, bool SP2 = false>
-__device__ __forceinline__ void gemm_phase(PG8_LAS unsigned char* lds, const Gemm g, const Sched& S, const Epi& E) {
-    int tid = threadIdx.x; asm volatile("" : "+v"(tid)); const int wid = __builtin_amdgcn_readfirstlane(tid >> 6), lane = tid & 63, wr = wid >> 2, wc = wid & 3, fr = lane & 15, fq = lane >> 4;
+__device__ __forceinline__ void gemm_phase(PG8_LAS unsigned char* lds, const Gemm g, const Sched& S, const Epi& E, int wave_s) {
+    int tid = wave_s * 64 + lane_id_mbcnt(); asm volatile("" : "+v"(tid));        const int wid = __builtin_amdgcn_readfirstlane(tid >> 6), lane = tid & 63, wr = wid >> 2, wc = wid & 3, fr = lane & 15, fq = lane >> 4;
     const int K = g.K, nt = K / BK;
     unsigned voffA[2], voffB[2];
 #pragma unroll
@@ -282,16 +283,22 @@
 
 struct Args { const float* in[20]; float* out; unsigned char* ws; int ph_lo, ph_hi; };
 
+template <int CTRL> __device__ __forceinline__ float dpp_f(float v) { return __int_as_float(__builtin_amdgcn_update_dpp(0, __float_as_int(v), CTRL, 0xf, 0xf, false)); }
+__device__ __forceinline__ float xor16_sum(float v) { const auto r = __builtin_amdgcn_permlane16_swap(__float_as_uint(v), __float_as_uint(v), false, false); return __uint_as_float(r[0]) + __uint_as_float(r[1]); }
+__device__ __forceinline__ float xor32_sum(float v) { const auto r = __builtin_amdgcn_permlane32_swap(__float_as_uint(v), __float_as_uint(v), false, false); return __uint_as_float(r[0]) + __uint_as_float(r[1]); }
+__device__ __forceinline__ float xor16_max(float v) { const auto r = __builtin_amdgcn_permlane16_swap(__float_as_uint(v), __float_as_uint(v), false, false); return fmaxf(__uint_as_float(r[0]), __uint_as_float(r[1])); }
+__device__ __forceinline__ float xor32_max(float v) { const auto r = __builtin_amdgcn_permlane32_swap(__float_as_uint(v), __float_as_uint(v), false, false); return fmaxf(__uint_as_float(r[0]), __uint_as_float(r[1])); }
 __device__ __forceinline__ float wave_sum(float v) {
-#pragma unroll
-    for (int o = 1; o < 64; o <<= 1) v += __shfl_xor(v, o);
+    v += dpp_f<0x128>(v); v += dpp_f<0x124>(v); v += dpp_f<0x122>(v); v += dpp_f<0x121>(v);
+    v = xor16_sum(v); v = xor32_sum(v);
     return v;
 }
 __device__ __forceinline__ float wave_incl_scan(float v, int lane) {
 #pragma unroll
-    for (int o = 1; o < 64; o <<= 1) { const float t = __shfl_up(v, o); if (lane >= o) v += t; }
+    for (int o = 1; o < 64; o <<= 1) { const float t = __int_as_float(__builtin_amdgcn_ds_bpermute(((lane - o) & 63) << 2, __float_as_int(v))); if (lane >= o) v += t; }
     return v;
 }
+__device__ __forceinline__ float lane63(float v) { return __int_as_float(__builtin_amdgcn_readlane(__float_as_int(v), 63)); }
 typedef short v4i16_t __attribute__((ext_vector_type(4)));
 __device__ __forceinline__ s16x4 ldtr(LAS unsigned char* p) { return __builtin_bit_cast(s16x4, __builtin_amdgcn_ds_read_tr16_b64_v4i16((LAS v4i16_t*)p)); }
 __device__ __forceinline__ bf16x8 cat8(s16x4 lo, s16x4 hi) { return (bf16x8){lo[0], lo[1], lo[2], lo[3], hi[0], hi[1], hi[2], hi[3]}; }
@@ -318,7 +325,12 @@
     LDS_WAIT();
 }
 
-__device__ __forceinline__ void phase_prep(const Args& a, LAS unsigned char* lds, int tid, int lane, int wave, int bx, int G) {
+struct SideItem { const float* src; bf16_t* dst; int nsrc; int mode; };
+constexpr int IPL32 = 38400 + 1024 + 8192 + 4096 + 22528 + 11264;
+__device__ __forceinline__ SideItem side_decode(const Args& a, int l, int it, int lane);
+__device__ __forceinline__ void side_issue(const SideItem& s, float (&v)[16]);
+__device__ __forceinline__ void side_drain(const SideItem& s, const float (&v)[16]);
+__device__ __forceinline__ void phase_prep(const Args& a, LAS unsigned char* lds, int tid, int lane, int wave, int bx, int G, int nlayers) {
     float* MOD = (float*)(a.ws + WS_MOD);
     const float* cin = a.in[1]; const float* w_mod = a.in[5]; const float* b_mod = a.in[6];
     LAS f32x4* red = (LAS f32x4*)lds;
@@ -342,7 +354,7 @@
     LAS float* scr = (LAS float*)(lds + wave * 8704);
     const int gw = bx * 8 + wave, NGW = G * 8;
     constexpr int IPL = 19200 + 512 + 4096 + 2048 + 11264 + 5632;
-    for (int it = gw; it < 2 * IPL; it += NGW) {
+    for (int it = gw; it < nlayers * IPL; it += NGW) {
         const int l = it / IPL; int r = it % IPL;
         unsigned char* wb = a.ws + WS_W + (size_t)l * WL_BYTES;
         if (r < 19200) { const int kb = r / 600, nb = r % 600, n0 = nb * 32;
@@ -361,6 +373,9 @@
         r -= 11264;
         { const int kb = r >> 6, nb = r & 63; tr_item(a.in[18] + (size_t)l * D_FF * 2048, 2048, (bf16_t*)(wb + WO_FO), D_FF, kb * 64, nb * 32, nb * 32, scr, lane); }
     }
+    if (nlayers == 1) {
+        for (int it = 32 * NGW + gw; it < IPL32; it += NGW) { float v[16]; const SideItem sd = side_decode(a, 1, it, lane); side_issue(sd, v); side_drain(sd, v); }
+    }
 }
 
 template <bool FINAL>
@@ -460,13 +475,13 @@
 #pragma unroll
                 for (int e = 0; e < 4; ++e) mx = fmaxf(mx, S[tt][e]);
         }
-        mx = fmaxf(mx, __shfl_xor(mx, 16)); mx = fmaxf(mx, __shfl_xor(mx, 32));
+        mx = xor16_max(mx); mx = xor32_max(mx);
         float sum = 0.f;
 #pragma unroll
         for (int tt = 0; tt < 9; ++tt)
 #pragma unroll
             for (int e = 0; e < 4; ++e) { const float p = __expf(S[tt][e] - mx); S[tt][e] = p; sum += p; }
-        sum += __shfl_xor(sum, 16); sum += __shfl_xor(sum, 32);
+        sum = xor16_sum(sum); sum = xor32_sum(sum);
         bf16x8 Pf[5];
 #pragma unroll
         for (int kk = 0; kk < 5; ++kk) { u32x4 w; w.x = cvt_pk_bf16(S[2 * kk][0], S[2 * kk][1]); w.y = cvt_pk_bf16(S[2 * kk][2], S[2 * kk][3]);
@@ -494,6 +509,38 @@
 #undef ATT_LOAD
 }
 
+__device__ __forceinline__ SideItem side_decode(const Args& a, int l, int it, int lane) {
+    SideItem s; s.src = nullptr; s.dst = nullptr; s.nsrc = 0; s.mode = 0;
+    if (it >= IPL32) return s;
+    unsigned char* wb = a.ws + WS_W + (size_t)l * WL_BYTES;
+    const float* W; bf16_t* WT; int K, Nsrc, kb, nb, s0;
+    int r = it;
+    if (r < 38400) { kb = r / 600; nb = r % 600; const int n0 = nb * 32; s0 = n0 < 14848 ? n0 : (n0 < 18944 ? n0 + 64 : (n0 < 19008 ? 14848 + (n0 - 18944) : -1));
+        W = a.in[7] + (size_t)l * 2048 * N_IN; Nsrc = N_IN; WT = (bf16_t*)(wb + WO_IN); K = 2048; }
+    else if ((r -= 38400) < 1024) { kb = r >> 6; nb = r & 63; s0 = nb * 32; W = a.in[14] + (size_t)l * 512 * 2048; Nsrc = 2048; WT = (bf16_t*)(wb + WO_A); K = 512; }
+    else if ((r -= 1024) < 8192) { kb = r >> 6; nb = r & 63; s0 = nb * 32; W = a.in[15] + (size_t)l * 4096 * 2048; Nsrc = 2048; WT = (bf16_t*)(wb + WO_S); K = 4096; }
+    else if ((r -= 8192) < 4096) { kb = r >> 6; nb = r & 63; s0 = nb * 32; W = a.in[16] + (size_t)l * 2048 * 2048; Nsrc = 2048; WT = (bf16_t*)(wb + WO_O); K = 2048; }
+    else if ((r -= 4096) < 22528) { kb = r / 352; nb = r % 352; const int n0 = nb * 32, t = n0 >> 8, j = n0 & 255; s0 = j < 128 ? 128 * t + j : D_FF + 128 * t + (j - 128);
+        W = a.in[17] + (size_t)l * 2048 * 2 * D_FF; Nsrc = 2 * D_FF; WT = (bf16_t*)(wb + WO_FI); K = 2048; }
+    else { r -= 22528; kb = r >> 6; nb = r & 63; s0 = nb * 32; W = a.in[18] + (size_t)l * D_FF * 2048; Nsrc = 2048; WT = (bf16_t*)(wb + WO_FO); K = D_FF; }
+    const int n = lane & 31, kh = lane >> 5, k0 = kb * 32 + 16 * kh;
+    s.dst = WT + (size_t)(nb * 32 + n) * K + k0; s.nsrc = Nsrc;
+    if (s0 < 0) { s.mode = 2; } else { s.mode = 1; s.src = W + (size_t)k0 * Nsrc + s0 + n; }
+    return s;
+}
+__device__ __forceinline__ void side_issue(const SideItem& s, float (&v)[16]) {
+    if (s.mode == 1) {
+#pragma unroll
+        for (int j = 0; j < 16; ++j) v[j] = s.src[(size_t)j * s.nsrc]; }
+}
+__device__ __forceinline__ void side_drain(const SideItem& s, const float (&v)[16]) {
+    if (s.mode == 0) return;
+    u32x4 w0 = {0u, 0u, 0u, 0u}, w1 = {0u, 0u, 0u, 0u};
+    if (s.mode == 1) { w0.x = cvt_pk_bf16(v[0], v[1]); w0.y = cvt_pk_bf16(v[2], v[3]); w0.z = cvt_pk_bf16(v[4], v[5]); w0.w = cvt_pk_bf16(v[6], v[7]);
+        w1.x = cvt_pk_bf16(v[8], v[9]); w1.y = cvt_pk_bf16(v[10], v[11]); w1.z = cvt_pk_bf16(v[12], v[13]); w1.w = cvt_pk_bf16(v[14], v[15]); }
+    *(u32x4*)s.dst = w0; *(u32x4*)(s.dst + 8) = w1;
+}
+
 __device__ __forceinline__ void phase_convbc(const bf16_t* P, bf16_t* HBC, const float* conv_w, const float* conv_b, int tid, int bx, int G) {
     const int chunk = tid & 255, rh = tid >> 8, col = 4096 + chunk * 8;
     float cw[4][8], cbias[8];
@@ -522,9 +569,9 @@
     }
 }
 
-template <int VAR>
+template <int VAR, bool SIDE>
 __device__ __forceinline__ void ssd_unit(bf16_t* P, const bf16_t* HBC, const float* DT, const float* conv_w, const float* conv_b, float dtb, float Aneg, float Dk,
-                                         LAS unsigned char* lds, int b, int hd, int tid_, int lane_, int wave_) {
+                                         LAS unsigned char* lds, int b, int hd, int tid_, int lane_, int wave_, const Args& sa, int sgw, int sngw) {
     int tid = tid_; asm volatile("" : "+v"(tid)); const int lane = tid & 63, wave = __builtin_amdgcn_readfirstlane(tid >> 6);
     constexpr int XS = 144, BS = 272;
     LAS unsigned char* Xs = lds; LAS unsigned char* Xw = lds + 18432; LAS unsigned char* Bm = lds + 36864; LAS unsigned char* Cm = lds + 71680; LAS unsigned char* Hs = lds + 106496;
@@ -537,7 +584,8 @@
     LAS unsigned char* bcdst = (bcch < 16 ? Bm + bcch * 16 : Cm + (bcch - 16) * 16) + bcrow * BS;
     LAS float* cwt = (LAS float*)(lds + 126976);
     if (tid < 320) { const int j = tid >> 6, cc = tid & 63; cwt[tid] = j < 4 ? conv_w[j * 6144 + hd * 64 + cc] : conv_b[hd * 64 + cc]; }
-    for (int i = tid; i < 17408 / 16; i += 512) *(LAS u32x4*)(Hs + i * 16) = (u32x4){0u, 0u, 0u, 0u};
+    { u32x4 zq = {0u, 0u, 0u, 0u}; asm volatile("" : "+v"(zq));
+      for (int i = tid; i < 17408 / 16; i += 512) *(LAS u32x4*)(Hs + i * 16) = zq; }
     f32x4 hacc[4];
 #pragma unroll
     for (int pt = 0; pt < 4; ++pt) hacc[pt] = (f32x4){0.f, 0.f, 0.f, 0.f};
@@ -551,10 +599,13 @@
 #define SSD_SCAN(par_) do { LAS float* dtv_ = scal + (par_) * 128; LAS float* acum_ = scal + 256 + (par_) * 128; LAS float* wl_ = scal + 512 + (par_) * 128; \
         const float x0 = dr0 + dtb, x1 = dr1 + dtb; \
         const float dt0 = x0 > 20.f ? x0 : log1pf(expf(x0)), dt1 = x1 > 20.f ? x1 : log1pf(expf(x1)); \
-        const float s0 = wave_incl_scan(dt0 * Aneg, lane); const float tot0 = __shfl(s0, 63); \
-        const float s1 = wave_incl_scan(dt1 * Aneg, lane) + tot0; const float tot = __shfl(s1, 63); \
+        const float s0 = wave_incl_scan(dt0 * Aneg, lane); const float tot0 = lane63(s0); \
+        const float s1 = wave_incl_scan(dt1 * Aneg, lane) + tot0; const float tot = lane63(s1); \
         dtv_[lane] = dt0; dtv_[64 + lane] = dt1; acum_[lane] = s0 * 1.4426950408889634f; acum_[64 + lane] = s1 * 1.4426950408889634f;     \
         wl_[lane] = dt0 * __expf(tot - s0); wl_[64 + lane] = dt1 * __expf(tot - s1); } while (0)
+    SideItem sd0; float sv0[16]; sd0.src = nullptr; sd0.dst = nullptr; sd0.nsrc = 0; sd0.mode = 0;
+#pragma unroll
+    for (int j = 0; j < 16; ++j) sv0[j] = 0.f;
     SSD_LOADS(0); SSD_LOADS_BC(0);
     if (wave == 0) SSD_SCAN(0);
     __syncthreads();
@@ -597,6 +648,7 @@
             *(LAS u32x4*)(Xw + (xr0 + rr) * XS + xch * 16) = w; }
 #pragma unroll
         for (int i = 0; i < 8; ++i) *(LAS u32x4*)(bcdst + 16 * i * BS) = bcraw[i];
+        if (SIDE) { side_drain(sd0, sv0); sd0.mode = 0; }
         __syncthreads();
         if (c + 1 < 32 && !(VAR & 2)) SSD_LOADS(c + 1);
         {
@@ -622,6 +674,7 @@
             const float eal = __builtin_amdgcn_exp2f(acl);
 #pragma unroll
             for (int pt = 0; pt < 4; ++pt) Y[pt] *= eal;
+            __builtin_amdgcn_sched_barrier(0);
             f32x4 Gt[8];
             f32x4 penv;
 #pragma unroll
@@ -652,13 +705,16 @@
                         const s16x4 xhi = ldtr(xbase + (32 * kk + 16) * XS + pt * 32);
                         Y[pt] = mfma16(cat8(xlo, xhi), Pf, Y[pt]); }
                 } }
+            __builtin_amdgcn_sched_barrier(0);
             if (c + 1 < 32 && !(VAR & 2)) SSD_LOADS_BC(c + 1);
+            if (SIDE) { sd0 = side_decode(sa, 1, sgw + sngw * c, lane); side_issue(sd0, sv0); }
 #pragma unroll
             for (int pt = 0; pt < 4; ++pt) { const int p0 = 16 * pt + 4 * q4;
                 const u32x2 xv = *(const LAS u32x2*)(Xs + l * XS + p0 * 2);
                 const f32x4 xf = {bflo(xv.x), bfhi(xv.x), bflo(xv.y), bfhi(xv.y)}, zf = {bflo(zv[pt].x), bfhi(zv[pt].x), bflo(zv[pt].y), bfhi(zv[pt].y)};
                 const f32x4 yv = (Y[pt] + Dk * xf) * zf;
                 u32x2 pk; pk.x = cvt_pk_bf16(yv[0], yv[1]); pk.y = cvt_pk_bf16(yv[2], yv[3]); if (!(VAR & 1)) *(u32x2*)(zp + 16 * pt) = pk; else asm volatile("" :: "v"(pk.x), "v"(pk.y)); }
+            __builtin_amdgcn_sched_barrier(0);
             const float et = __builtin_amdgcn_exp2f(acum[127]);
 #pragma unroll
             for (int pt = 0; pt < 4; ++pt) hacc[pt] *= et;
@@ -685,6 +741,7 @@
 #undef SSD_LOADS
 #undef SSD_LOADS_BC
 #undef SSD_SCAN
+    if (SIDE) { side_drain(sd0, sv0); }
     __syncthreads();
 }
 
@@ -719,9 +776,7 @@
         for (int gg = 0; gg < 8; ++gg) { const u32x4 v = yv[gg];
             ss[gg] = (bflo(v.x) * bflo(v.x) + bfhi(v.x) * bfhi(v.x)) + (bflo(v.y) * bflo(v.y) + bfhi(v.y) * bfhi(v.y)) + (bflo(v.z) * bflo(v.z) + bfhi(v.z) * bfhi(v.z)) + (bflo(v.w) * bflo(v.w) + bfhi(v.w) * bfhi(v.w)); }
 #pragma unroll
-        for (int o = 1; o < 64; o <<= 1) {
-#pragma unroll
-            for (int gg = 0; gg < 8; ++gg) ss[gg] += __shfl_xor(ss[gg], o); }
+        for (int gg = 0; gg < 8; ++gg) ss[gg] = wave_sum(ss[gg]);
 #pragma unroll
         for (int gg = 0; gg < 8; ++gg) { const u32x4 v = yv[gg];
             const float rs = 1.0f / sqrtf(ss[gg] * (1.0f / 512.0f) + 1e-6f);
@@ -748,13 +803,13 @@
     if ((++_sp & 255u) == 0u) { if (xb_ld(&(bar)[XB_TMO])) break; if (_sp > XB_SPIN_CAP) { atomicAdd(&(bar)[XB_TMO], 1u); break; } } } } while (0)
 
 struct XcdBarrier {
-    unsigned* bar; unsigned x;
+    unsigned* bar; unsigned x; int w0;
     volatile LAS unsigned* st;
 };
 
-__device__ __forceinline__ XcdBarrier xcd_barrier_post(unsigned* bar, volatile LAS unsigned* st) {
-    XcdBarrier b; b.bar = bar; b.x = xb_xcc_id(); b.st = st;
-    if (threadIdx.x == 0) (void)xb_add(&bar[XB_XCNT(b.x)], 1u);
+__device__ __forceinline__ XcdBarrier xcd_barrier_post(unsigned* bar, volatile LAS unsigned* st, int tid0_, int wv_) {
+    XcdBarrier b; b.bar = bar; b.x = xb_xcc_id(); b.st = st; b.w0 = wv_;
+    if (tid0_ == 0) (void)xb_add(&bar[XB_XCNT(b.x)], 1u);
     return b;
 }
 __device__ __forceinline__ void xcd_barrier_complete(unsigned* bar, unsigned x, unsigned& nloc, unsigned& nx) {
@@ -774,8 +829,8 @@
 __device__ __forceinline__ void xcd_barrier(const XcdBarrier& b) {
     asm volatile("s_waitcnt vmcnt(0)" ::: "memory");
     __syncthreads();
-    if (threadIdx.x == 0) {
-        unsigned* bar = b.bar;
+    if (b.w0 == 0 && pg8::lane_id_mbcnt() == 0) {
+        unsigned* bar = b.bar; asm volatile("" : "+s"(bar));
         __builtin_amdgcn_s_waitcnt(0);
         unsigned nloc = b.st[0], nx = b.st[1];
         if (nloc == 0u) { xcd_barrier_complete(bar, b.x, nloc, nx); b.st[0] = nloc; b.st[1] = nx; }
@@ -814,57 +869,59 @@
     LAS unsigned char* lds = (LAS unsigned char*)lds_raw;
     cg::grid_group grid = cg::this_grid();
     const int bx = blockIdx.x, G = gridDim.x, NGW = G * 8;
+    const int tid0 = threadIdx.x;
+    const int wv_s = __builtin_amdgcn_readfirstlane(tid0 >> 6);
     const int lo = a.ph_lo, hi = a.ph_hi;
     volatile LAS unsigned* MISC = (volatile LAS unsigned*)(lds + LDS_BYTES - 64);
-    if (threadIdx.x < 16) MISC[threadIdx.x] = 0u;
+    if (tid0 < 16) MISC[tid0] = 0u;
     __syncthreads();
-    const XcdBarrier xbar = xcd_barrier_post((unsigned*)(a.ws + WS_CTL), MISC);
-#define PH_IDS int tid = threadIdx.x; asm volatile("" : "+v"(tid)); const int lane = tid & 63, wave = __builtin_amdgcn_readfirstlane(tid >> 6), gw = bx * 8 + wave; (void)lane; (void)gw
-    unsigned char* ws = a.ws;
-    float* MOD = (float*)(ws + WS_MOD); float* LSE = (float*)(ws + WS_LSE); float* DT = (float*)(ws + WS_DT);
-    bf16_t* H = (bf16_t*)(ws + WS_H); bf16_t* P = (bf16_t*)(ws + WS_PROJ);
+    const XcdBarrier xbar = xcd_barrier_post((unsigned*)(a.ws + WS_CTL), MISC, tid0, wv_s);
+#define PH_IDS int tid = wv_s * 64 + pg8::lane_id_mbcnt(); asm volatile("" : "+v"(tid)); const int lane = tid & 63, wave = __builtin_amdgcn_readfirstlane(tid >> 6), gw = bx * 8 + wave; (void)lane; (void)gw
     float* out = a.out;
+#define PH_PTRS unsigned char* ws = a.ws; asm volatile("" : "+s"(ws)); float* MOD = (float*)(ws + WS_MOD); float* LSE = (float*)(ws + WS_LSE); float* DT = (float*)(ws + WS_DT); \
+    bf16_t* H = (bf16_t*)(ws + WS_H); bf16_t* P = (bf16_t*)(ws + WS_PROJ); const float* mod = MOD + (size_t)l * 4 * 12288; unsigned char* wb = ws + WS_W + (size_t)l * WL_BYTES; \
+    (void)LSE; (void)DT; (void)H; (void)P; (void)mod; (void)wb
 #define IN(k) (lo <= (k) && (k) < hi)
 #define SEAM(k) do { if (IN(k) && IN((k) + 1)) xcd_barrier(xbar); } while (0)
     if (lo < -1000) grid.sync();
-    if (IN(0)) { PH_IDS; phase_prep(a, lds, tid, lane, wave, bx, G); }
+    const bool side = false;
+    if (IN(0)) { PH_IDS; phase_prep(a, lds, tid, lane, wave, bx, G, side ? 1 : 2); }
     SEAM(0);
 #if PROBE_MODE == 5
-    if (IN(0) && IN(1)) { { PH_IDS; phase_prep(a, lds, tid, lane, wave, bx, G); } grid.sync(); }
+    if (IN(0) && IN(1)) { { PH_IDS; phase_prep(a, lds, tid, lane, wave, bx, G, 2); } xcd_barrier(xbar); }
 #endif
 #pragma unroll 1
     for (int l = 0; l < 2; ++l) {
         const int pb = 1 + 10 * l;
-        const float* mod = MOD + (size_t)l * 4 * 12288;
-        unsigned char* wb = ws + WS_W + (size_t)l * WL_BYTES;
         const float* xin = (l == 0) ? a.in[0] : out;
-        if (IN(pb + 0)) { PH_IDS; phase_norm<false>(xin, a.in[3] + l * 2048, mod + 2048, mod, H, nullptr, lane, gw, NGW); }
+        if (IN(pb + 0)) { PH_PTRS; PH_IDS; phase_norm<false>(xin, a.in[3] + l * 2048, mod + 2048, mod, H, nullptr, lane, gw, NGW); }
         SEAM(pb + 0);
 #if PROBE_MODE == 6
         if (IN(pb + 0) && IN(pb + 1)) { { PH_IDS; phase_norm<false>(xin, a.in[3] + l * 2048, mod + 2048, mod, H, nullptr, lane, gw, NGW); } grid.sync(); }
 #endif
-        if (IN(pb + 1)) { pg8::Gemm g{H, (const bf16_t*)(wb + WO_IN), M_TOK, NPROJ, 2048, 2048}; pg8::StaticOrder S; S.init(M_TOK, NPROJ, G, bx);
-            pg8::EpiProj E{P, DT}; pg8::gemm_phase<pg8::EpiProj, pg8::StaticOrder, true, true>(lds, g, S, E); }
+        if (IN(pb + 1)) { PH_PTRS; pg8::Gemm g{H, (const bf16_t*)(wb + WO_IN), M_TOK, NPROJ, 2048, 2048}; pg8::StaticOrder S; S.init(M_TOK, NPROJ, G, bx);
+            pg8::EpiProj E{P, DT}; pg8::gemm_phase<pg8::EpiProj, pg8::StaticOrder, true, true>(lds, g, S, E, wv_s); }
         SEAM(pb + 1);
-        if (IN(pb + 2)) { PH_IDS;
+        if (IN(pb + 2)) { PH_PTRS; PH_IDS;
             phase_attn(P, LSE, a.in[2], lds, bx, G, tid);
             phase_convbc(P, H, a.in[8] + (size_t)l * 4 * 6144, a.in[9] + (size_t)l * 6144, tid, bx, G);
         }
         SEAM(pb + 2);
-        if (IN(pb + 3)) { PH_IDS;
+        if (IN(pb + 3)) { PH_PTRS; PH_IDS;
             for (int u = bx; u < 256; u += G) {
                 const int xcd = u & 7, slot = u >> 3, gb = xcd * 4 + (slot >> 3), b = gb >> 3, hd = (gb & 7) * 8 + (slot & 7);
-                ssd_unit<0>(P, H, DT, a.in[8] + (size_t)l * 4 * 6144, a.in[9] + (size_t)l * 6144, a.in[10][l * 64 + hd], -expf(a.in[11][l * 64 + hd]), a.in[12][l * 64 + hd], lds, b, hd, tid, lane, wave); }
+                if (l == 0 && side) ssd_unit<0, true>(P, H, DT, a.in[8] + (size_t)l * 4 * 6144, a.in[9] + (size_t)l * 6144, a.in[10][l * 64 + hd], -expf(a.in[11][l * 64 + hd]), a.in[12][l * 64 + hd], lds, b, hd, tid, lane, wave, a, gw, NGW);
+                else ssd_unit<0, false>(P, H, DT, a.in[8] + (size_t)l * 4 * 6144, a.in[9] + (size_t)l * 6144, a.in[10][l * 64 + hd], -expf(a.in[11][l * 64 + hd]), a.in[12][l * 64 + hd], lds, b, hd, tid, lane, wave, a, gw, NGW); }
             phase_attn_merge(P, LSE, lane, gw, NGW);
         }
         SEAM(pb + 3);
-        if (IN(pb + 4)) { PH_IDS; phase_merge(P, LSE, a.in[13] + (size_t)l * 4096, lane, gw, NGW); }
+        if (IN(pb + 4)) { PH_PTRS; PH_IDS; phase_merge(P, LSE, a.in[13] + (size_t)l * 4096, lane, gw, NGW); }
         SEAM(pb + 4);
-        if (IN(pb + 5)) {
+        if (IN(pb + 5)) { PH_PTRS;
             { pg8::Gemm g{P + COL_Q, (const bf16_t*)(wb + WO_A), M_TOK, 2048, 512, NPROJ}; pg8::StaticOrder S; S.init(M_TOK, 2048, G, bx);
-              pg8::EpiGate<0> E{H, 2048, P + COL_GA, NPROJ}; pg8::gemm_phase<pg8::EpiGate<0>, pg8::StaticOrder, true, true>(lds, g, S, E); }
+              pg8::EpiGate<0> E{H, 2048, P + COL_GA, NPROJ}; pg8::gemm_phase<pg8::EpiGate<0>, pg8::StaticOrder, true, true>(lds, g, S, E, wv_s); }
             { pg8::Gemm g{P + COL_Z, (const bf16_t*)(wb + WO_S), M_TOK, 2048, 4096, NPROJ}; pg8::StaticOrder S; S.init(M_TOK, 2048, G, bx);
-              pg8::EpiGate<1> E{H, 2048, P + COL_GS, NPROJ}; pg8::gemm_phase<pg8::EpiGate<1>, pg8::StaticOrder, true, true>(lds, g, S, E); }
+              pg8::EpiGate<1> E{H, 2048, P + COL_GS, NPROJ}; pg8::gemm_phase<pg8::EpiGate<1>, pg8::StaticOrder, true, true>(lds, g, S, E, wv_s); }
         }
         SEAM(pb + 5);
 #if PROBE_MODE > 0
@@ -874,7 +931,7 @@
 #elif PROBE_MODE == 2
             for (int u = bx; u < 256; u += G) {
                 const int xcd = u & 7, slot = u >> 3, gb = xcd * 4 + (slot >> 3), b = gb >> 3, hd = (gb & 7) * 8 + (slot & 7);
-                ssd_unit<PROBE_VAR>(P, H, DT, a.in[8] + (size_t)l * 4 * 6144, a.in[9] + (size_t)l * 6144, a.in[10][l * 64 + hd], -expf(a.in[11][l * 64 + hd]), a.in[12][l * 64 + hd], lds, b, hd, tid, lane, wave); }
+                ssd_unit<PROBE_VAR, false>(P, H, DT, a.in[8] + (size_t)l * 4 * 6144, a.in[9] + (size_t)l * 6144, a.in[10][l * 64 + hd], -expf(a.in[11][l * 64 + hd]), a.in[12][l * 64 + hd], lds, b, hd, tid, lane, wave, a, gw, NGW); }
 #elif PROBE_MODE == 3
             phase_merge(P, LSE, a.in[13] + (size_t)l * 4096, lane, gw, NGW);
 #elif PROBE_MODE == 4
@@ -882,16 +939,16 @@
 #endif
             grid.sync(); }
 #endif
-        if (IN(pb + 6)) { pg8::Gemm g{H, (const bf16_t*)(wb + WO_O), M_TOK, 2048, 2048, 2048}; pg8::StaticOrder S; S.init(M_TOK, 2048, G, bx);
-            pg8::EpiRes E{xin, out, mod + 4096, 12288}; pg8::gemm_phase<pg8::EpiRes, pg8::StaticOrder, true, true>(lds, g, S, E); }
+        if (IN(pb + 6)) { PH_PTRS; pg8::Gemm g{H, (const bf16_t*)(wb + WO_O), M_TOK, 2048, 2048, 2048}; pg8::StaticOrder S; S.init(M_TOK, 2048, G, bx);
+            pg8::EpiRes E{xin, out, mod + 4096, 12288}; pg8::gemm_phase<pg8::EpiRes, pg8::StaticOrder, true, true>(lds, g, S, E, wv_s); }
         SEAM(pb + 6);
-        if (IN(pb + 7)) { PH_IDS; phase_norm<false>(out, a.in[4] + l * 2048, mod + 8192, mod + 6144, H, nullptr, lane, gw, NGW); }
+        if (IN(pb + 7)) { PH_PTRS; PH_IDS; phase_norm<false>(out, a.in[4] + l * 2048, mod + 8192, mod + 6144, H, nullptr, lane, gw, NGW); }
         SEAM(pb + 7);
-        if (IN(pb + 8)) { pg8::Gemm g{H, (const bf16_t*)(wb + WO_FI), M_TOK, 2 * D_FF, 2048, 2048}; pg8::StaticOrder S; S.init(M_TOK, 2 * D_FF, G, bx);
-            pg8::EpiSwiglu E{P, D_FF}; pg8::gemm_phase<pg8::EpiSwiglu, pg8::StaticOrder, true, true>(lds, g, S, E); }
+        if (IN(pb + 8)) { PH_PTRS; pg8::Gemm g{H, (const bf16_t*)(wb + WO_FI), M_TOK, 2 * D_FF, 2048, 2048}; pg8::StaticOrder S; S.init(M_TOK, 2 * D_FF, G, bx);
+            pg8::EpiSwiglu E{P, D_FF}; pg8::gemm_phase<pg8::EpiSwiglu, pg8::StaticOrder, true, true>(lds, g, S, E, wv_s); }
         SEAM(pb + 8);
-        if (IN(pb + 9)) { pg8::Gemm g{P, (const bf16_t*)(wb + WO_FO), M_TOK, 2048, D_FF, D_FF}; pg8::StaticOrder S; S.init(M_TOK, 2048, G, bx);
-            pg8::EpiRes E{out, out, mod + 10240, 12288}; pg8::gemm_phase<pg8::EpiRes, pg8::StaticOrder, true, true>(lds, g, S, E); }
+        if (IN(pb + 9)) { PH_PTRS; pg8::Gemm g{P, (const bf16_t*)(wb + WO_FO), M_TOK, 2048, D_FF, D_FF}; pg8::StaticOrder S; S.init(M_TOK, 2048, G, bx);
+            pg8::EpiRes E{out, out, mod + 10240, 12288}; pg8::gemm_phase<pg8::EpiRes, pg8::StaticOrder, true, true>(lds, g, S, E, wv_s); }
         SEAM(pb + 9);
     }
 #if PROBE_MODE == 7
```

Result: no change. 6.152 ms (-0.2%).
